# Kernel tuning notes

Measured on AMD Instinct MI355X. Metric: run time of the kernel, lower is better.

## Reference

```python
"""Four-layer hybrid bidirectional encoder trunk.

Layer pattern (DEPTH=4): [A+B] -> [C] -> [A+B] -> [C], each token-mixer sub-layer
followed by a ConvFFN channel mixer.
  A: windowed grouped-query attention (|t-s|<=128) with per-head sink logit, banded blocks.
  B: LongNet-style dilated sliding-window attention, head groups (w,d) in
     {(128,1),(512,4),(2048,16)}, keys gathered by stride, group outputs merged by
     softmax-denominator weights.
  C: differential attention (two softmax maps, learned lambda, per-head RMSNorm).
All softmax heads use ALiBi (-m_h*|t-s|). Every sub-layer: sandwich RMSNorm with
adaLN shift/scale (pre) and gate (post) from the conditioning vector c.

Inputs: x (BATCH, SEQ, D_MODEL), c (BATCH, D_MODEL) + stacked per-layer parameters.
Output: (BATCH, SEQ, D_MODEL).
"""
import math
import jax
import jax.numpy as jnp
from jax import lax

D_MODEL = 2048
BATCH = 2
SEQ = 4096
DEPTH = 4

HEAD_DIM = 128
N_MIX_HEADS = D_MODEL // HEAD_DIM
A_Q_HEADS = N_MIX_HEADS // 4
A_KV_HEADS = max(1, A_Q_HEADS // 2)
A_GROUP = A_Q_HEADS // A_KV_HEADS
A_RADIUS = 128
B_PAIRS = ((128, 1), (512, 4), (2048, 16))
B_N_GROUPS = len(B_PAIRS)
B_HEADS_PER_GROUP = (N_MIX_HEADS - A_Q_HEADS) // B_N_GROUPS
B_KV_HEADS = B_HEADS_PER_GROUP
AB_IN_WIDTH = HEAD_DIM * (A_Q_HEADS + 2 * A_KV_HEADS + B_N_GROUPS * B_HEADS_PER_GROUP + 2 * B_KV_HEADS)
AB_OUT_WIDTH = HEAD_DIM * (A_Q_HEADS + B_HEADS_PER_GROUP)
C_HEADS = D_MODEL // (2 * HEAD_DIM)
C_IN_WIDTH = 3 * D_MODEL
D_FF = (D_MODEL * 43 // 16 + 127) // 128 * 128
CONV_WIDTH = 3
QBLOCK = 128
EPS = 1e-6
NEG_INF = -1e30
N_EVEN = (DEPTH + 1) // 2
N_ODD = DEPTH // 2


def rms_norm(x, g):
    xf = x.astype(jnp.float32)
    y = xf * lax.rsqrt(jnp.mean(xf * xf, axis=-1, keepdims=True) + EPS)
    return (y * g.astype(jnp.float32)).astype(x.dtype)


def alibi_slopes(n):
    return 2.0 ** (-8.0 * jnp.arange(1, n + 1, dtype=jnp.float32) / n)


def banded_attention(q, k, v, radius, slopes, step, sink=None):
    """Bidirectional band attention |i-j|<=radius in blocks of `radius` queries.
    q: (Z, L, Hk, G, Dh); k, v: (Z, L, Hk, Dh); slopes/sink: (Hk, G).
    ALiBi distance = step*|i-j|. Returns out (Z, L, Hk, G, Dh), log-denominator (Z, L, Hk, G)."""
    z, length, hk, g, dh = q.shape
    nb = -(-length // radius)
    pad = nb * radius - length
    qb = jnp.pad(q, ((0, 0), (0, pad), (0, 0), (0, 0), (0, 0))).reshape(z, nb, radius, hk, g, dh)
    kv_pad = ((0, 0), (radius, radius + pad), (0, 0), (0, 0))

    def windows(t):
        tb = jnp.pad(t, kv_pad).reshape(z, nb + 2, radius, hk, dh)
        return jnp.concatenate([tb[:, :-2], tb[:, 1:-1], tb[:, 2:]], axis=2)

    kw, vw = windows(k), windows(v)
    s = jnp.einsum('znqhgd,znkhd->znhgqk', qb, kw).astype(jnp.float32) * (dh ** -0.5)
    qpos = jnp.arange(nb * radius).reshape(nb, radius)
    kpos = jnp.arange(nb)[:, None] * radius - radius + jnp.arange(3 * radius)[None, :]
    dist = jnp.abs(kpos[:, None, :] - qpos[:, :, None])
    valid = (dist <= radius) & (kpos >= 0)[:, None, :] & (kpos < length)[:, None, :]
    bias = -(slopes.astype(jnp.float32)[None, :, :, None, None]
             * (step * dist).astype(jnp.float32)[:, None, None])
    s = jnp.where(valid[:, None, None], s + bias, NEG_INF)
    m = s.max(axis=-1)
    if sink is not None:
        sk = sink.astype(jnp.float32)[None, None, :, :, None]
        m = jnp.maximum(m, sk)
    p = jnp.exp(s - m[..., None])
    den = p.sum(axis=-1)
    if sink is not None:
        den = den + jnp.exp(sk - m)
    o = jnp.einsum('znhgqk,znkhd->znqhgd', p.astype(v.dtype), vw).astype(jnp.float32)
    den_t = jnp.transpose(den, (0, 1, 4, 2, 3))
    lse_t = jnp.transpose(m + jnp.log(den), (0, 1, 4, 2, 3))
    o = (o / den_t[..., None]).reshape(z, nb * radius, hk, g, dh)[:, :length]
    lse = lse_t.reshape(z, nb * radius, hk, g)[:, :length]
    return o.astype(q.dtype), lse


def fold_stride(t, d):
    b, s = t.shape[0], t.shape[1]
    rest = t.shape[2:]
    t = jnp.moveaxis(t.reshape((b, s // d, d) + rest), 2, 1)
    return t.reshape((b * d, s // d) + rest)


def unfold_stride(t, d, b):
    l = t.shape[1]
    rest = t.shape[2:]
    t = jnp.moveaxis(t.reshape((b, d, l) + rest), 1, 2)
    return t.reshape((b, l * d) + rest)


def local_dilated_mixer(h, w_in, w_out, sink):
    """Mixers A and B as parallel head groups of one combined projection."""
    b, s, _ = h.shape
    proj = h @ w_in
    sizes = [A_Q_HEADS * HEAD_DIM, A_KV_HEADS * HEAD_DIM, A_KV_HEADS * HEAD_DIM,
             B_N_GROUPS * B_HEADS_PER_GROUP * HEAD_DIM, B_KV_HEADS * HEAD_DIM, B_KV_HEADS * HEAD_DIM]
    idx = [sum(sizes[:i + 1]) for i in range(len(sizes) - 1)]
    qa, ka, va, qb, kb, vb = jnp.split(proj, idx, axis=-1)
    slopes = alibi_slopes(N_MIX_HEADS)

    qa = qa.reshape(b, s, A_KV_HEADS, A_GROUP, HEAD_DIM)
    ka = ka.reshape(b, s, A_KV_HEADS, HEAD_DIM)
    va = va.reshape(b, s, A_KV_HEADS, HEAD_DIM)
    oa, _ = banded_attention(qa, ka, va, A_RADIUS, slopes[:A_Q_HEADS].reshape(A_KV_HEADS, A_GROUP), 1,
                             sink=sink.reshape(A_KV_HEADS, A_GROUP))
    oa = oa.reshape(b, s, A_Q_HEADS * HEAD_DIM)

    qb = qb.reshape(b, s, B_N_GROUPS, B_HEADS_PER_GROUP, HEAD_DIM)
    kb = kb.reshape(b, s, B_KV_HEADS, HEAD_DIM)
    vb = vb.reshape(b, s, B_KV_HEADS, HEAD_DIM)
    outs, lses = [], []
    for gi, (window, dil) in enumerate(B_PAIRS):
        radius = window // (2 * dil)
        start = A_Q_HEADS + gi * B_HEADS_PER_GROUP
        sl = slopes[start:start + B_HEADS_PER_GROUP][:, None]
        o, lse = banded_attention(fold_stride(qb[:, :, gi], dil)[:, :, :, None, :],
                                  fold_stride(kb, dil), fold_stride(vb, dil), radius, sl, dil)
        outs.append(unfold_stride(o[:, :, :, 0], dil, b))
        lses.append(unfold_stride(lse[..., 0], dil, b))
    wts = jax.nn.softmax(jnp.stack(lses, axis=0), axis=0)
    ob = jnp.sum(wts[..., None] * jnp.stack(outs, axis=0).astype(jnp.float32), axis=0)
    ob = ob.astype(h.dtype).reshape(b, s, B_HEADS_PER_GROUP * HEAD_DIM)
    return jnp.concatenate([oa, ob], axis=-1) @ w_out


def diff_attention(h, w_in, w_out, lam_params, subln_g, lambda_init):
    """Mixer C: dense bidirectional differential attention, swept in query blocks."""
    b, s, _ = h.shape
    q, k, v = jnp.split(h @ w_in, 3, axis=-1)
    q = q.reshape(b, s, C_HEADS, 2, HEAD_DIM)
    k = k.reshape(b, s, C_HEADS, 2, HEAD_DIM)
    v = v.reshape(b, s, C_HEADS, 2 * HEAD_DIM)
    lp = lam_params.astype(jnp.float32)
    lam = jnp.exp(jnp.sum(lp[0] * lp[1])) - jnp.exp(jnp.sum(lp[2] * lp[3])) + lambda_init
    slopes = alibi_slopes(C_HEADS)
    nb = s // QBLOCK
    qblocks = jnp.moveaxis(q.reshape(b, nb, QBLOCK, C_HEADS, 2, HEAD_DIM), 1, 0)
    kpos = jnp.arange(s)
    scale = HEAD_DIM ** -0.5

    def block(args):
        qblk, start = args
        sc = jnp.einsum('bqhjd,bkhjd->bhjqk', qblk, k).astype(jnp.float32) * scale
        qpos = start + jnp.arange(QBLOCK)
        dist = jnp.abs(qpos[:, None] - kpos[None, :]).astype(jnp.float32)
        sc = sc - slopes[None, :, None, None, None] * dist
        a = jax.nn.softmax(sc, axis=-1)
        attn = a[:, :, 0] - lam * a[:, :, 1]
        return jnp.einsum('bhqk,bkhe->bqhe', attn.astype(v.dtype), v)

    o = lax.map(block, (qblocks, jnp.arange(nb) * QBLOCK))
    o = jnp.moveaxis(o, 0, 1).reshape(b, s, C_HEADS, 2 * HEAD_DIM)
    o = rms_norm(o, subln_g) * (1.0 - lambda_init)
    return o.reshape(b, s, D_MODEL) @ w_out


def conv_ffn(h, w_up, conv_w, conv_b, w_down):
    """Gated MLP with centred depthwise conv (width 3) on the activated branch."""
    gate, up = jnp.split(h @ w_up, 2, axis=-1)
    gp = jnp.pad(gate, ((0, 0), (1, 1), (0, 0)))
    gate = gp[:, :-2] * conv_w[0] + gp[:, 1:-1] * conv_w[1] + gp[:, 2:] * conv_w[2] + conv_b
    return (jax.nn.gelu(gate, approximate=True) * up) @ w_down


def setup_inputs(seed: int = 0) -> dict:
    key = jax.random.key(seed)
    ks = jax.random.split(key, 16)

    def nrm(k, shape, scale):
        return jax.random.normal(k, shape, jnp.float32) * scale

    return {
        "x": nrm(ks[0], (BATCH, SEQ, D_MODEL), 1.0),
        "c": nrm(ks[1], (BATCH, D_MODEL), 1.0),
        "ada_w": nrm(ks[2], (DEPTH, D_MODEL, 6 * D_MODEL), D_MODEL ** -0.5),
        "ada_b": nrm(ks[3], (DEPTH, 6 * D_MODEL), 0.02),
        "norm_g": 1.0 + nrm(ks[4], (DEPTH, 4, D_MODEL), 0.02),
        "ab_w_in": nrm(ks[5], (N_EVEN, D_MODEL, AB_IN_WIDTH), D_MODEL ** -0.5),
        "ab_w_out": nrm(ks[6], (N_EVEN, AB_OUT_WIDTH, D_MODEL), AB_OUT_WIDTH ** -0.5),
        "a_sink": nrm(ks[7], (N_EVEN, A_Q_HEADS), 0.5),
        "c_w_in": nrm(ks[8], (N_ODD, D_MODEL, C_IN_WIDTH), D_MODEL ** -0.5),
        "c_w_out": nrm(ks[9], (N_ODD, D_MODEL, D_MODEL), D_MODEL ** -0.5),
        "c_lambda": nrm(ks[10], (N_ODD, 4, HEAD_DIM), 0.1),
        "c_subln_g": 1.0 + nrm(ks[11], (N_ODD, 2 * HEAD_DIM), 0.02),
        "ffn_w_up": nrm(ks[12], (DEPTH, D_MODEL, 2 * D_FF), D_MODEL ** -0.5),
        "ffn_conv_w": nrm(ks[13], (DEPTH, CONV_WIDTH, D_FF), CONV_WIDTH ** -0.5),
        "ffn_conv_b": nrm(ks[14], (DEPTH, D_FF), 0.02),
        "ffn_w_down": nrm(ks[15], (DEPTH, D_FF, D_MODEL), D_FF ** -0.5),
    }


def reference(x, c, ada_w, ada_b, norm_g, ab_w_in, ab_w_out, a_sink, c_w_in, c_w_out,
              c_lambda, c_subln_g, ffn_w_up, ffn_conv_w, ffn_conv_b, ffn_w_down):
    cond = jax.nn.silu(c)
    for layer in range(DEPTH):
        mod = cond @ ada_w[layer] + ada_b[layer]
        sh1, sc1, g1, sh2, sc2, g2 = [m[:, None, :] for m in jnp.split(mod, 6, axis=-1)]
        h = rms_norm(x, norm_g[layer, 0]) * (1.0 + sc1) + sh1
        j = layer // 2
        if layer % 2 == 0:
            y = local_dilated_mixer(h, ab_w_in[j], ab_w_out[j], a_sink[j])
        else:
            lambda_init = 0.8 - 0.6 * math.exp(-0.3 * layer)
            y = diff_attention(h, c_w_in[j], c_w_out[j], c_lambda[j], c_subln_g[j], lambda_init)
        x = x + g1 * rms_norm(y, norm_g[layer, 1])
        h = rms_norm(x, norm_g[layer, 2]) * (1.0 + sc2) + sh2
        y = conv_ffn(h, ffn_w_up[layer], ffn_conv_w[layer], ffn_conv_b[layer], ffn_w_down[layer])
        x = x + g2 * rms_norm(y, norm_g[layer, 3])
    return x
```

## Files before the change

### kernel.hip

```cpp
#include <hip/hip_runtime.h>
#include <cstdio>
#include <cstdint>
namespace pg8 {
#define PG8_LAS __attribute__((address_space(3)))
typedef unsigned short bf16_t;
typedef short bf16x8 __attribute__((ext_vector_type(8)));
typedef float f32x4 __attribute__((ext_vector_type(4)));
typedef unsigned u32x4 __attribute__((ext_vector_type(4)));
constexpr int BM = 256, BK = 64, HALF = 128, HTB = HALF * BK * 2  , STAGE_BYTES = 8 * HTB, NXCD = 8, WGM = 8;

__host__ __device__ __forceinline__ int lds_byte(int r, int c) { const int st = (r >> 4) * 2 + (c >> 5), rr = r & 15, cc = c & 31, ob = rr * 64 + cc * 2; return st * 1024 + (ob ^ (((ob >> 9) & 1) << 5)); }
__host__ __device__ __forceinline__ void stage_rc(int b, int& R, int& C) { const int st = b / 1024, sb = b % 1024, swz = sb ^ (((sb >> 9) & 1) << 5); R = (st >> 1) * 16 + swz / 64; C = (st & 1) * 32 + (swz % 64) / 2; }
__host__ __device__ __forceinline__ int perm32(int rho) { const int n = rho >> 4, i = rho & 15; return 8 * (i >> 2) + 4 * n + (i & 3); }

struct Unit { int pm, pn; };
struct Gemm { const bf16_t* A; const bf16_t* Bt; int M, N, K; };

struct StaticOrder {
    int nM, nN, nwg, G, c;
    __host__ __device__ void init(int M, int N, int G_, int c_) { nM = M / BM; nN = N / BM; nwg = nM * nN; G = G_; c = c_; }
    __host__ __device__ bool next(int i, Unit& u) const {
        const long L = (long)i * G + c; if (L >= nwg) return false;
        int wgid = (int)L; { const int q = nwg / NXCD, r = nwg % NXCD, xcd = wgid % NXCD, off = wgid / NXCD; wgid = (xcd < r ? xcd * (q + 1) : r * (q + 1) + (xcd - r) * q) + off; }
        const int nig = WGM * nN, gid = wgid / nig, fm = gid * WGM, gsz = (nM - fm) < WGM ? (nM - fm) : WGM;
        u.pm = fm + ((wgid % nig) % gsz); u.pn = (wgid % nig) / gsz; return true;
    }
    __device__ __forceinline__ void a_ready(const Unit&) const {}
    __device__ __forceinline__ void done(const Unit&) const {}
};

__device__ __forceinline__ unsigned cvt_pk_bf16(float lo, float hi) { unsigned r; asm volatile("v_cvt_pk_bf16_f32 %0, %1, %2" : "=v"(r) : "v"(lo), "v"(hi)); return r; }
typedef float f32x2 __attribute__((ext_vector_type(2)));
__device__ __forceinline__ f32x2 gelu_pk(f32x2 v) {
    const f32x2 av = __builtin_elementwise_abs(v), d = av * 0.2316418882f + 1.0f;
    f32x2 t; t.x = __builtin_amdgcn_rcpf(d.x); t.y = __builtin_amdgcn_rcpf(d.y);
    f32x2 q = t * 0.5307027145f + (-0.7265760135f); q = q * t + 0.7107068705f; q = q * t + (-0.142248368f); q = q * t + 0.127414796f; q = q * t;
    const f32x2 s = (v * v) * (-0.72134752044f);
    f32x2 e; e.x = __builtin_amdgcn_exp2f(s.x); e.y = __builtin_amdgcn_exp2f(s.y);
    const f32x2 m = v * (q * e), r = v - m;
    f32x2 o; o.x = v.x < 0.f ? m.x : r.x; o.y = v.y < 0.f ? m.y : r.y; return o;
}

template <int ACT  > struct EpiBf16 {
    static constexpr bool PERM = true, AFTER_DRAIN = false; static_assert(ACT == 0 || ACT == 1, "EpiBf16: ACT is 0 (none) or 1 (gelu_pk)");
    bf16_t* O; int ldc; const float* bias; int split_cols; size_t split_stride; float scale0;
    __device__ __forceinline__ void operator()(const f32x4 (&acc)[2][2][4][2], const Unit& u, int wr, int wc, int fr, int fq) const {
        const int row0 = u.pm * BM + wr * 64 + fr; int colt = u.pn * BM; bf16_t* base = O;
        float sc = 1.f; if (split_cols) { const int t = colt / split_cols; base += (size_t)t * split_stride; colt -= t * split_cols; if (t == 0) sc = scale0; }
        const int col0 = colt + wc * 32 + 8 * fq, bcol0 = u.pn * BM + wc * 32 + 8 * fq;
        f32x4 bv[2][2];
#pragma unroll
        for (int bj = 0; bj < 2; ++bj)
#pragma unroll
            for (int n = 0; n < 2; ++n) bv[bj][n] = bias ? *(const f32x4*)(bias + bcol0 + bj * HALF + 4 * n) : (f32x4){0.f, 0.f, 0.f, 0.f};
#pragma unroll
        for (int ai = 0; ai < 2; ++ai)
#pragma unroll
            for (int m = 0; m < 4; ++m) { bf16_t* rowp = base + (size_t)(row0 + ai * HALF + m * 16) * ldc + col0;
#pragma unroll
                for (int bj = 0; bj < 2; ++bj) { f32x4 v0 = acc[ai][bj][m][0] + bv[bj][0], v1 = acc[ai][bj][m][1] + bv[bj][1];
                    if (ACT == 1) { f32x2 a = gelu_pk((f32x2){v0[0], v0[1]}), b = gelu_pk((f32x2){v0[2], v0[3]}), c = gelu_pk((f32x2){v1[0], v1[1]}), d = gelu_pk((f32x2){v1[2], v1[3]});
                        v0 = (f32x4){a.x, a.y, b.x, b.y}; v1 = (f32x4){c.x, c.y, d.x, d.y}; }
                    v0 = v0 * sc; v1 = v1 * sc; u32x4 w; w.x = cvt_pk_bf16(v0[0], v0[1]); w.y = cvt_pk_bf16(v0[2], v0[3]); w.z = cvt_pk_bf16(v1[0], v1[1]); w.w = cvt_pk_bf16(v1[2], v1[3]);
                    *(u32x4*)(rowp + bj * HALF) = w; } }
    }
};
struct EpiF32 {
    static constexpr bool PERM = false, AFTER_DRAIN = false;
    float* C; int ldc; const float* bias;
    __device__ __forceinline__ void operator()(const f32x4 (&acc)[2][2][4][2], const Unit& u, int wr, int wc, int fr, int fq) const {
        const int row0 = u.pm * BM + wr * 64 + fr, col0 = u.pn * BM + wc * 32 + 4 * fq;
        f32x4 bv[2][2];
#pragma unroll
        for (int bj = 0; bj < 2; ++bj)
#pragma unroll
            for (int n = 0; n < 2; ++n) bv[bj][n] = bias ? *(const f32x4*)(bias + col0 + bj * HALF + n * 16) : (f32x4){0.f, 0.f, 0.f, 0.f};
#pragma unroll
        for (int ai = 0; ai < 2; ++ai)
#pragma unroll
            for (int m = 0; m < 4; ++m) { float* rowp = C + (size_t)(row0 + ai * HALF + m * 16) * ldc + col0;
#pragma unroll
                for (int bj = 0; bj < 2; ++bj)
#pragma unroll
                    for (int n = 0; n < 2; ++n) *(f32x4*)(rowp + bj * HALF + n * 16) = acc[ai][bj][m][n] + bv[bj][n]; }
    }
};

template <int CTRL> __device__ __forceinline__ float dpp_mov(float x) { return __builtin_bit_cast(float, __builtin_amdgcn_mov_dpp(__builtin_bit_cast(int, x), CTRL, 0xf, 0xf, true)); }
template <int CTRL> __device__ __forceinline__ float dpp_upd(float old, float x) { return __builtin_bit_cast(float, __builtin_amdgcn_update_dpp(__builtin_bit_cast(int, old), __builtin_bit_cast(int, x), CTRL, 0xf, 0xf, false)); }
__device__ __forceinline__ float gelu_tanh_mul(float v, float up) {
    const float e = __builtin_amdgcn_exp2f(v * fmaf(v * v, -0.10294324f, -2.3022082f));
    return v * up * __builtin_amdgcn_rcpf(1.f + e);
}
struct EpiAct {
    static constexpr bool PERM = true, AFTER_DRAIN = false;
    bf16_t* ACT; int dff; const float* cw; const float* cb; float* HG; float* HU; PG8_LAS float* bnd;
    __device__ __forceinline__ void operator()(const f32x4 (&acc)[2][2][4][2], const Unit& u, int wr, int wc, int fr, int fq) const {
        const int chl = wc * 32 + 8 * fq, ch = u.pn * 128 + chl;
        if (fr == 0) {
#pragma unroll
            for (int ai = 0; ai < 2; ++ai) { PG8_LAS float* p = bnd + ((2 * ai + wr) * 2 + 0) * 128 + chl; *(PG8_LAS f32x4*)p = acc[ai][0][0][0]; *(PG8_LAS f32x4*)(p + 4) = acc[ai][0][0][1]; } }
        if (fr == 15) {
#pragma unroll
            for (int ai = 0; ai < 2; ++ai) { PG8_LAS float* p = bnd + ((2 * ai + wr) * 2 + 1) * 128 + chl; *(PG8_LAS f32x4*)p = acc[ai][0][3][0]; *(PG8_LAS f32x4*)(p + 4) = acc[ai][0][3][1]; } }
        if (wr == 0 && fr <= 1) { float* p = HG + ((size_t)u.pm * 4 + fr) * dff + ch; *(f32x4*)p = acc[0][0][0][0]; *(f32x4*)(p + 4) = acc[0][0][0][1];
            if (fr == 0) { float* q = HU + ((size_t)u.pm * 2 + 0) * dff + ch; *(f32x4*)q = acc[0][1][0][0]; *(f32x4*)(q + 4) = acc[0][1][0][1]; } }
        if (wr == 1 && fr >= 14) { float* p = HG + ((size_t)u.pm * 4 + 2 + (fr - 14)) * dff + ch; *(f32x4*)p = acc[1][0][3][0]; *(f32x4*)(p + 4) = acc[1][0][3][1];
            if (fr == 15) { float* q = HU + ((size_t)u.pm * 2 + 1) * dff + ch; *(f32x4*)q = acc[1][1][3][0]; *(f32x4*)(q + 4) = acc[1][1][3][1]; } }
        f32x4 w0[2], w1[2], w2[2], bb[2];
#pragma unroll
        for (int n = 0; n < 2; ++n) { w0[n] = *(const f32x4*)(cw + ch + 4 * n); w1[n] = *(const f32x4*)(cw + dff + ch + 4 * n); w2[n] = *(const f32x4*)(cw + 2 * dff + ch + 4 * n); bb[n] = *(const f32x4*)(cb + ch + 4 * n); }
        asm volatile("s_waitcnt lgkmcnt(0)" ::: "memory"); __builtin_amdgcn_s_barrier(); asm volatile("" ::: "memory");
        f32x4 bp[2][2], bn[2][2];
#pragma unroll
        for (int ai = 0; ai < 2; ++ai) { const int c = 2 * ai + wr;
#pragma unroll
            for (int n = 0; n < 2; ++n) {
                bp[ai][n] = c > 0 ? *(const PG8_LAS f32x4*)(bnd + ((c - 1) * 2 + 1) * 128 + chl + 4 * n) : (f32x4){0.f, 0.f, 0.f, 0.f};
                bn[ai][n] = c < 3 ? *(const PG8_LAS f32x4*)(bnd + ((c + 1) * 2 + 0) * 128 + chl + 4 * n) : (f32x4){0.f, 0.f, 0.f, 0.f}; } }
        const int row0 = u.pm * BM + wr * 64 + fr;
#pragma unroll
        for (int ai = 0; ai < 2; ++ai)
#pragma unroll
            for (int m = 0; m < 4; ++m) {
                unsigned pk[4];
#pragma unroll
                for (int n = 0; n < 2; ++n) { float r[4];
#pragma unroll
                    for (int i = 0; i < 4; ++i) {
                        const float g = acc[ai][0][m][n][i];
                        const float oldp = (m == 0) ? bp[ai][n][i] : dpp_mov<0x121>(acc[ai][0][m == 0 ? 0 : m - 1][n][i]);
                        const float gp = dpp_upd<0x111>(oldp, g);
                        const float oldn = (m == 3) ? bn[ai][n][i] : dpp_mov<0x12F>(acc[ai][0][m == 3 ? 3 : m + 1][n][i]);
                        const float gn = dpp_upd<0x101>(oldn, g);
                        const float a = fmaf(w0[n][i], gp, fmaf(w1[n][i], g, fmaf(w2[n][i], gn, bb[n][i])));
                        r[i] = gelu_tanh_mul(a, acc[ai][1][m][n][i]);
                    }
                    pk[2 * n] = cvt_pk_bf16(r[0], r[1]); pk[2 * n + 1] = cvt_pk_bf16(r[2], r[3]); }
                u32x4 w; w.x = pk[0]; w.y = pk[1]; w.z = pk[2]; w.w = pk[3];
                *(u32x4*)(ACT + (size_t)(row0 + ai * HALF + m * 16) * dff + ch) = w;
            }
    }
};
template <class Epi, class Sched, bool ALIGN_EPI = false, bool SP2 = false>
__device__ __forceinline__ void gemm_phase(PG8_LAS unsigned char* lds, const Gemm g, const Sched& S, const Epi& E) {
    int tid_ = threadIdx.x; asm volatile("" : "+v"(tid_));
    const int tid = tid_, wid = __builtin_amdgcn_readfirstlane(tid >> 6), lane = tid & 63, wr = wid >> 2, wc = wid & 3, fr = lane & 15, fq = lane >> 4;
    const int K = g.K, nt = K / BK;
    unsigned voffA[2], voffB[2];
#pragma unroll
    for (int i = 0; i < 2; ++i) { int R, C; stage_rc(tid * 16 + i * 8192, R, C); const int Rb = Epi::PERM ? ((R & ~31) + perm32(R & 31)) : R;
        voffA[i] = (unsigned)(R * K + C) * 2u; voffB[i] = (unsigned)(Rb * K + C) * 2u; }
    const size_t kstep = (size_t)(BK * 2);
    const size_t hstep = (size_t)HALF * K * 2;
    const size_t tstep = 2 * hstep;
    const unsigned ldsw = (unsigned)wid * 1024u;
    const int aoff = lds_byte(wr * 64 + fr, fq * 8), boff = lds_byte(wc * 32 + fr, fq * 8);
#define PG8_SA(b, h) (((b) * 2 + (h)) * HTB)
#define PG8_SB(b, h) ((4 + (b) * 2 + (h)) * HTB)
#define PG8_STAGE(bufoff, gbase, voff) do { _Pragma("unroll") for (int _i = 0; _i < 2; ++_i) \
        __builtin_amdgcn_global_load_lds((const unsigned*)((const char*)(gbase) + (voff)[_i]), (PG8_LAS unsigned*)(lds + (bufoff) + ldsw + _i * 8192), 16, 0, 0); } while (0)
#define PG8_LDA(dst, b, h) do { _Pragma("unroll") for (int m = 0; m < 4; ++m) _Pragma("unroll") for (int k = 0; k < 2; ++k) dst[m][k] = *(const PG8_LAS bf16x8*)(lds + PG8_SA(b, h) + aoff + m * 2048 + k * 1024); } while (0)
#define PG8_LDB(dst, b, h) do { _Pragma("unroll") for (int n = 0; n < 2; ++n) _Pragma("unroll") for (int k = 0; k < 2; ++k) dst[n][k] = *(const PG8_LAS bf16x8*)(lds + PG8_SB(b, h) + boff + n * 2048 + k * 1024); } while (0)
#define PG8_MMA(ai, bj, At, Bt) do { __builtin_amdgcn_s_setprio(1); _Pragma("unroll") for (int m = 0; m < 4; ++m) _Pragma("unroll") for (int n = 0; n < 2; ++n) _Pragma("unroll") for (int k = 0; k < 2; ++k) \
        acc[ai][bj][m][n] = __builtin_amdgcn_mfma_f32_16x16x32_bf16(Bt[n][k], At[m][k], acc[ai][bj][m][n], 0, 0, 0); __builtin_amdgcn_s_setprio(0); } while (0)
#define PG8_WAIT_V(n) asm volatile("s_waitcnt vmcnt(" #n ")" ::: "memory")
#define PG8_WAIT_L(n) asm volatile("s_waitcnt lgkmcnt(" #n ")" ::: "memory")
#define PG8_BAR __builtin_amdgcn_s_barrier()
#define PG8_SCHED __builtin_amdgcn_sched_barrier(0)
    Unit cur, nxt; int ui = 0;
    if (!S.next(0, cur)) return;
    f32x4 acc[2][2][4][2];
#pragma unroll
    for (int a = 0; a < 2; ++a)
#pragma unroll
        for (int b = 0; b < 2; ++b)
#pragma unroll
            for (int m = 0; m < 4; ++m)
#pragma unroll
                for (int n = 0; n < 2; ++n) acc[a][b][m][n] = (f32x4){0.f, 0.f, 0.f, 0.f};
    bf16x8 At[4][2], B0[2][2], B1[2][2];
    const char* cA = (const char*)g.A + (size_t)cur.pm * tstep; const char* cB = (const char*)g.Bt + (size_t)cur.pn * tstep;
    S.a_ready(cur);
    if constexpr (SP2) {
        PG8_STAGE(PG8_SB(0, 0), cB, voffB); PG8_STAGE(PG8_SB(0, 1), cB + hstep, voffB); PG8_STAGE(PG8_SA(0, 0), cA, voffA); PG8_STAGE(PG8_SA(0, 1), cA + hstep, voffA);
        if (wr == 1) PG8_BAR;
        PG8_WAIT_V(2); PG8_BAR;
        PG8_STAGE(PG8_SB(1, 0), cB + kstep, voffB); PG8_STAGE(PG8_SA(1, 0), cA + kstep, voffA); PG8_STAGE(PG8_SB(1, 1), cB + hstep + kstep, voffB);
        PG8_WAIT_V(6); PG8_BAR;
    } else {
        PG8_STAGE(PG8_SB(0, 0), cB, voffB); PG8_STAGE(PG8_SA(0, 0), cA, voffA); PG8_STAGE(PG8_SB(0, 1), cB + hstep, voffB); PG8_STAGE(PG8_SA(0, 1), cA + hstep, voffA);
        if (wr == 1) PG8_BAR;
        PG8_WAIT_V(4); PG8_BAR;
        PG8_STAGE(PG8_SB(1, 0), cB + kstep, voffB); PG8_STAGE(PG8_SA(1, 0), cA + kstep, voffA); PG8_STAGE(PG8_SB(1, 1), cB + hstep + kstep, voffB);
        PG8_WAIT_V(6); PG8_BAR;
    }
    for (;;) {
        const bool has_next = S.next(ui + 1, nxt);
        const char* nA = has_next ? (const char*)g.A + (size_t)nxt.pm * tstep : cA; const char* nB = has_next ? (const char*)g.Bt + (size_t)nxt.pn * tstep : cB;
        for (int t = 0; t < nt; t += 2) {
            const bool last = (t == nt - 2);
            const char* a1 = cA + (size_t)(t + 1) * kstep;
            const char* a2 = last ? nA : cA + (size_t)(t + 2) * kstep; const char* b2 = last ? nB : cB + (size_t)(t + 2) * kstep;
            const char* a3 = a2 + kstep; const char* b3 = b2 + kstep;
            if (last && has_next) S.a_ready(nxt);
            if constexpr (SP2) {
            PG8_LDB(B0, 0, 0); PG8_LDB(B1, 0, 1); PG8_SCHED; PG8_LDA(At, 0, 0); PG8_STAGE(PG8_SA(1, 1), a1 + hstep, voffA);
            PG8_WAIT_V(8); PG8_WAIT_L(0); PG8_BAR; PG8_MMA(0, 0, At, B0); PG8_MMA(0, 1, At, B1); PG8_BAR; PG8_SCHED;
            PG8_LDA(At, 0, 1); PG8_STAGE(PG8_SB(0, 0), b2, voffB); PG8_STAGE(PG8_SB(0, 1), b2 + hstep, voffB); PG8_STAGE(PG8_SA(0, 0), a2, voffA);
            PG8_WAIT_V(8); PG8_WAIT_L(0); PG8_BAR; PG8_MMA(1, 0, At, B0); PG8_MMA(1, 1, At, B1); PG8_BAR; PG8_SCHED;
            PG8_LDB(B0, 1, 0); PG8_LDB(B1, 1, 1); PG8_SCHED; PG8_LDA(At, 1, 0); PG8_STAGE(PG8_SA(0, 1), a2 + hstep, voffA);
            PG8_WAIT_V(8); PG8_WAIT_L(0); PG8_BAR; PG8_MMA(0, 0, At, B0); PG8_MMA(0, 1, At, B1); PG8_BAR; PG8_SCHED;
            PG8_LDA(At, 1, 1); PG8_STAGE(PG8_SB(1, 0), b3, voffB); PG8_STAGE(PG8_SB(1, 1), b3 + hstep, voffB); PG8_STAGE(PG8_SA(1, 0), a3, voffA);
            PG8_WAIT_V(8); PG8_WAIT_L(0); PG8_BAR; PG8_MMA(1, 0, At, B0); PG8_MMA(1, 1, At, B1); PG8_BAR; PG8_SCHED;
            } else {
            PG8_LDB(B0, 0, 0); PG8_SCHED; PG8_LDA(At, 0, 0); PG8_STAGE(PG8_SA(1, 1), a1 + hstep, voffA);
            PG8_WAIT_L(8); PG8_BAR; PG8_WAIT_L(0); PG8_MMA(0, 0, At, B0); PG8_BAR; PG8_SCHED;
            PG8_LDB(B1, 0, 1); PG8_STAGE(PG8_SB(0, 0), b2, voffB);
            PG8_BAR; PG8_WAIT_L(0); PG8_MMA(0, 1, At, B1); PG8_BAR;
            PG8_LDA(At, 0, 1); PG8_STAGE(PG8_SA(0, 0), a2, voffA);
            PG8_BAR; PG8_WAIT_L(0); PG8_MMA(1, 0, At, B0); PG8_BAR; PG8_SCHED;
            PG8_STAGE(PG8_SB(0, 1), b2 + hstep, voffB);
            PG8_WAIT_V(6); PG8_BAR; PG8_MMA(1, 1, At, B1); PG8_BAR;
            PG8_LDB(B0, 1, 0); PG8_SCHED; PG8_LDA(At, 1, 0); PG8_STAGE(PG8_SA(0, 1), a2 + hstep, voffA);
            PG8_WAIT_L(8); PG8_BAR; PG8_WAIT_L(0); PG8_MMA(0, 0, At, B0); PG8_BAR; PG8_SCHED;
            PG8_LDB(B1, 1, 1); PG8_STAGE(PG8_SB(1, 0), b3, voffB);
            PG8_BAR; PG8_WAIT_L(0); PG8_MMA(0, 1, At, B1); PG8_BAR;
            PG8_LDA(At, 1, 1); PG8_STAGE(PG8_SA(1, 0), a3, voffA);
            PG8_BAR; PG8_WAIT_L(0); PG8_MMA(1, 0, At, B0); PG8_BAR; PG8_SCHED;
            PG8_STAGE(PG8_SB(1, 1), b3 + hstep, voffB);
            PG8_WAIT_V(6); PG8_BAR; PG8_MMA(1, 1, At, B1); PG8_BAR;
            }
        }
        if constexpr (ALIGN_EPI) { if (wr == 0) PG8_BAR; }
        if constexpr (!Epi::AFTER_DRAIN) { E(acc, cur, wr, wc, fr, fq); S.done(cur); }
        if (!has_next) break;
#pragma unroll
        for (int a = 0; a < 2; ++a)
#pragma unroll
            for (int b = 0; b < 2; ++b)
#pragma unroll
                for (int m = 0; m < 4; ++m)
#pragma unroll
                    for (int n = 0; n < 2; ++n) acc[a][b][m][n] = (f32x4){0.f, 0.f, 0.f, 0.f};
        cur = nxt; cA = nA; cB = nB; ++ui;
        if constexpr (ALIGN_EPI) { if (wr == 1) PG8_BAR; }
    }
    PG8_WAIT_V(0);
    if constexpr (!ALIGN_EPI) { if (wr == 0) PG8_BAR; }
    PG8_BAR;
    if constexpr (Epi::AFTER_DRAIN) { E.fused(acc, cur, wr, wc, fr, fq, lds, wid, lane); S.done(cur); }
#undef PG8_SA
#undef PG8_SB
#undef PG8_STAGE
#undef PG8_LDA
#undef PG8_LDB
#undef PG8_MMA
#undef PG8_WAIT_V
#undef PG8_WAIT_L
#undef PG8_BAR
#undef PG8_SCHED
}
}
namespace att {
typedef unsigned short bf16;
using bf16x8 = __attribute__((ext_vector_type(8))) short;
using s16x4  = __attribute__((ext_vector_type(4))) short;
using f32x16 = __attribute__((ext_vector_type(16))) float;
using u32x4  = __attribute__((ext_vector_type(4))) unsigned;
constexpr int   D = 128, NW = 8, QBLK = 32, KVBLK = 64;
constexpr float SCALE = 0.088388347648318440f;
constexpr float THR = 8.f;
constexpr int SHM_V = KVBLK * D * 2, SHM_K = KVBLK * D * 2, SHM_ATTN = 2 * SHM_V + 2 * SHM_K + NW * 64 * 4;
constexpr float MASKED = -1e30f, M_INIT = -1e28f;
#define KSWZ(row, colB) ((row) * 256 + ((colB) ^ (((row) & 7) << 4)))
#define SBAR() __builtin_amdgcn_sched_barrier(0)
__device__ __forceinline__ int crow(int r, int hi) { return (r & 3) + 8 * (r >> 2) + 4 * hi; }
__device__ __forceinline__ unsigned cvtpk(float lo, float hi) {
  unsigned r; asm volatile("v_cvt_pk_bf16_f32 %0, %1, %2" : "=v"(r) : "v"(lo), "v"(hi)); return r;
}
__device__ __forceinline__ void partialSM(f32x16& p0, f32x16& p1, float& m_reg, float& mn, float& alpha) {
  constexpr float C = SCALE * 1.4426950408889634f;
  float pmax = p0[0];
#pragma unroll
  for (int r = 1; r < 16; ++r) pmax = fmaxf(pmax, p0[r]);
#pragma unroll
  for (int r = 0; r < 16; ++r) pmax = fmaxf(pmax, p1[r]);
  { auto rr = __builtin_amdgcn_permlane32_swap(__float_as_uint(pmax), __float_as_uint(pmax), false, false);
    pmax = fmaxf(__uint_as_float(rr[0]), __uint_as_float(rr[1])); }
  if (__builtin_expect(__all(pmax - m_reg <= THR / SCALE), 1)) { mn = m_reg; alpha = 1.f; }
  else { mn = fmaxf(m_reg, pmax); alpha = __builtin_amdgcn_exp2f((m_reg - mn) * C); m_reg = mn; }
  float mnC = -mn * C;
#pragma unroll
  for (int r = 0; r < 16; ++r) p0[r] = fmaf(p0[r], C, mnC);
#pragma unroll
  for (int r = 0; r < 16; ++r) p1[r] = fmaf(p1[r], C, mnC);
#pragma unroll
  for (int r = 0; r < 16; ++r) p0[r] = __builtin_amdgcn_exp2f(p0[r]);
}
__device__ __forceinline__ void finishSM(f32x16& p0, f32x16& p1, float alpha, float& l_reg, bf16x8& pa0, bf16x8& pa1, bf16x8& pa2, bf16x8& pa3) {
#pragma unroll
  for (int r = 0; r < 16; ++r) p1[r] = __builtin_amdgcn_exp2f(p1[r]);
  float ps = 0;
#pragma unroll
  for (int r = 0; r < 16; ++r) ps += p0[r];
#pragma unroll
  for (int r = 0; r < 16; ++r) ps += p1[r];
  { auto rr = __builtin_amdgcn_permlane32_swap(__float_as_uint(ps), __float_as_uint(ps), false, false);
    ps = __uint_as_float(rr[0]) + __uint_as_float(rr[1]); }
  l_reg = l_reg * alpha + ps;
#define PK4(P, BASE, OUT) do { unsigned a0 = cvtpk(P[BASE + 0], P[BASE + 1]), a1 = cvtpk(P[BASE + 2], P[BASE + 3]);   \
    unsigned b0 = cvtpk(P[BASE + 4], P[BASE + 5]), b1 = cvtpk(P[BASE + 6], P[BASE + 7]);                              \
    auto r0 = __builtin_amdgcn_permlane32_swap(a0, b0, false, false); auto r1 = __builtin_amdgcn_permlane32_swap(a1, b1, false, false); \
    u32x4 w = {r0[0], r1[0], r0[1], r1[1]}; OUT = *reinterpret_cast<bf16x8*>(&w); } while (0)
  PK4(p0, 0, pa0); PK4(p0, 8, pa1); PK4(p1, 0, pa2); PK4(p1, 8, pa3);
#undef PK4
}
template <bool BAND>
__device__ __forceinline__ void qkt(f32x16& p0, f32x16& p1, const bf16* Ks, const bf16x8* qr, int r32, int hi, float dq, float kf0, float nsl, float radius, float Lf, int side) {
  if (!BAND && side != 0) {
    const float ns = side > 0 ? nsl : -nsl, t = ns * dq;
#pragma unroll
    for (int r = 0; r < 16; ++r) { const float c0 = (float)((r & 3) + 8 * (r >> 2)); p0[r] = fmaf(ns, -c0, t); p1[r] = fmaf(ns, -(c0 + 32.f), t); }
  } else
#pragma unroll
  for (int r = 0; r < 16; ++r) {
    const float c0 = (float)((r & 3) + 8 * (r >> 2));
    const float d0 = dq - c0, d1 = dq - (c0 + 32.f);
    float b0 = nsl * fabsf(d0), b1 = nsl * fabsf(d1);
    if (BAND) {
      const float ka = kf0 + c0, kb = kf0 + (c0 + 32.f);
      const bool v0 = (fabsf(d0) <= radius) && (ka >= 0.f) && (ka < Lf);
      const bool v1 = (fabsf(d1) <= radius) && (kb >= 0.f) && (kb < Lf);
      b0 = v0 ? b0 : MASKED; b1 = v1 ? b1 : MASKED;
    }
    p0[r] = b0; p1[r] = b1;
  }
#pragma unroll
  for (int d0 = 0; d0 < 8; ++d0) { int cb = (d0 * 16 + hi * 8) * 2;
    bf16x8 b0 = *reinterpret_cast<const bf16x8*>((const char*)Ks + KSWZ(r32, cb));
    bf16x8 b1 = *reinterpret_cast<const bf16x8*>((const char*)Ks + KSWZ(32 + r32, cb));
    p0 = __builtin_amdgcn_mfma_f32_32x32x16_bf16(b0, qr[d0], p0, 0, 0, 0);
    p1 = __builtin_amdgcn_mfma_f32_32x32x16_bf16(b1, qr[d0], p1, 0, 0, 0); }
}
__device__ __forceinline__ int v_st(int k, int c) { const int kk = (k & ~0xC) | ((k & 4) << 1) | ((k & 8) >> 1); return ((kk >> 3) * 4 + (c >> 5)) * 512 + ((kk & 7) * 32 + (c & 31)) * 2; }
__device__ __forceinline__ int v_rd_base(int lane) { return ((lane & 3) << 3) | (((lane >> 2) & 3) << 6) | (((lane >> 4) & 1) << 5) | (((lane >> 5) & 1) << 8); }
constexpr int v_rd_off(int d0, int ks, int half) { return d0 * 512 + ks * 4096 + half * 2048; }
template <int OFF> __device__ __forceinline__ s16x4 tr_read(int vb) {
  s16x4 r; asm volatile("ds_read_b64_tr_b16 %0, %1 offset:%2" : "=&v"(r) : "v"(vb), "i"(OFF) : "memory"); return r;
}
template <int D0> __device__ __forceinline__ void pv_one(f32x16& od, int vb, bf16x8 pa0, bf16x8 pa1, bf16x8 pa2, bf16x8 pa3) {
  const s16x4 l0 = tr_read<v_rd_off(D0, 0, 0)>(vb), h0 = tr_read<v_rd_off(D0, 0, 1)>(vb), l1 = tr_read<v_rd_off(D0, 1, 0)>(vb), h1 = tr_read<v_rd_off(D0, 1, 1)>(vb);
  const s16x4 l2 = tr_read<v_rd_off(D0, 2, 0)>(vb), h2 = tr_read<v_rd_off(D0, 2, 1)>(vb), l3 = tr_read<v_rd_off(D0, 3, 0)>(vb), h3 = tr_read<v_rd_off(D0, 3, 1)>(vb);
  asm volatile("s_waitcnt lgkmcnt(0)" ::: "memory"); SBAR();
#define PK(L, H) (bf16x8){L[0], L[1], L[2], L[3], H[0], H[1], H[2], H[3]}
  od = __builtin_amdgcn_mfma_f32_32x32x16_bf16(pa0, PK(l0, h0), od, 0, 0, 0);
  od = __builtin_amdgcn_mfma_f32_32x32x16_bf16(pa1, PK(l1, h1), od, 0, 0, 0);
  od = __builtin_amdgcn_mfma_f32_32x32x16_bf16(pa2, PK(l2, h2), od, 0, 0, 0);
  od = __builtin_amdgcn_mfma_f32_32x32x16_bf16(pa3, PK(l3, h3), od, 0, 0, 0);
#undef PK
}
__device__ __forceinline__ void pv_d0(f32x16* o, int vb, bf16x8 pa0, bf16x8 pa1, bf16x8 pa2, bf16x8 pa3) {
  pv_one<0>(o[0], vb, pa0, pa1, pa2, pa3); pv_one<1>(o[1], vb, pa0, pa1, pa2, pa3); pv_one<2>(o[2], vb, pa0, pa1, pa2, pa3); pv_one<3>(o[3], vb, pa0, pa1, pa2, pa3);
}

#define ATT_GAS __attribute__((address_space(1)))
struct UnitArgs {
  const ATT_GAS bf16* Q; long ldq;
  const ATT_GAS bf16* K; const ATT_GAS bf16* V; long ldk;
  int q0, L, kt0, nt;
  float nsl, radius, m_init, l_init;
  ATT_GAS float* Of; ATT_GAS bf16* Ob; long ldo;
  ATT_GAS float* lse; long ldl;
};

template <bool BAND, int SDEPTH>
__device__ __forceinline__ void attn_unit(const UnitArgs& a_in, char* lds) {
  UnitArgs a = a_in;
  asm volatile("" : "+s"(a.Q), "+s"(a.ldq), "+s"(a.K), "+s"(a.V), "+s"(a.ldk));
  asm volatile("" : "+s"(a.q0), "+s"(a.L), "+s"(a.kt0), "+s"(a.nt));
  asm volatile("" : "+s"(a.Of), "+s"(a.Ob), "+s"(a.ldo), "+s"(a.lse), "+s"(a.ldl));
  int tid_ = threadIdx.x; asm volatile("" : "+v"(tid_));
  const int tid = tid_, wid = tid >> 6, lane = tid & 63, r32 = lane & 31, hi = lane >> 5;
  bf16* V_lds = (bf16*)lds; bf16* K_lds = (bf16*)(lds + 2 * SHM_V);
  float* ws = (float*)(lds + 2 * SHM_V + 2 * SHM_K) + wid * 64; float* li_l = ws; float* al_l = ws + 32;
  float m_reg = a.m_init, l_reg = a.l_init; f32x16 o[4] = {}; bf16x8 qr[8];
  const ATT_GAS bf16* Qw = a.Q + (long)(wid * QBLK + r32) * a.ldq + hi * 8;
#pragma unroll
  for (int d0 = 0; d0 < 8; ++d0) qr[d0] = *reinterpret_cast<const ATT_GAS bf16x8*>(Qw + d0 * 16);
  const int sr = tid >> 4, sc = (tid & 15) * 8, vst0 = v_st(sr, sc), vst1 = v_st(32 + sr, sc);
  const int vb0 = (int)(uintptr_t)V_lds + v_rd_base(lane);
  const float qf = (float)(a.q0 + wid * QBLK + r32), Lf = (float)a.L, nsl = a.nsl, radius = a.radius;
  const int Lm1 = a.L - 1, kt0 = a.kt0, qw0 = a.q0 + __builtin_amdgcn_readfirstlane(wid) * QBLK;
  const ATT_GAS bf16* Kp = a.K; const ATT_GAS bf16* Vp = a.V; const long ldk = a.ldk;
  struct { bf16x8 vs0, vs1, ks0, ks1; } sr_[SDEPTH];
  const unsigned lofs = (unsigned)((sr * ldk + sc) * 2);
  const ATT_GAS char* Kc = (const ATT_GAS char*)Kp; const ATT_GAS char* Vc = (const ATT_GAS char*)Vp; const long ldk32 = 32 * ldk * 2, ldk64 = 64 * ldk * 2;
#define SLOAD(i, t) do { if constexpr (BAND) { const int k0_ = (kt0 + (t)) * KVBLK; int ra_ = k0_ + sr, rb_ = k0_ + 32 + sr;                   \
    ra_ = ra_ < 0 ? 0 : (ra_ > Lm1 ? Lm1 : ra_); rb_ = rb_ < 0 ? 0 : (rb_ > Lm1 ? Lm1 : rb_);                                          \
    sr_[i].vs0 = *reinterpret_cast<const ATT_GAS bf16x8*>(&Vp[(long)ra_ * ldk + sc]); sr_[i].vs1 = *reinterpret_cast<const ATT_GAS bf16x8*>(&Vp[(long)rb_ * ldk + sc]); \
    sr_[i].ks0 = *reinterpret_cast<const ATT_GAS bf16x8*>(&Kp[(long)ra_ * ldk + sc]); sr_[i].ks1 = *reinterpret_cast<const ATT_GAS bf16x8*>(&Kp[(long)rb_ * ldk + sc]); } \
  else { const long tb_ = (long)(kt0 + (t)) * ldk64;                                                                                       \
    sr_[i].vs0 = *reinterpret_cast<const ATT_GAS bf16x8*>(Vc + tb_ + lofs); sr_[i].vs1 = *reinterpret_cast<const ATT_GAS bf16x8*>(Vc + tb_ + ldk32 + lofs); \
    sr_[i].ks0 = *reinterpret_cast<const ATT_GAS bf16x8*>(Kc + tb_ + lofs); sr_[i].ks1 = *reinterpret_cast<const ATT_GAS bf16x8*>(Kc + tb_ + ldk32 + lofs); } } while (0)
#define SWRITE(b, i) do { *(bf16x8*)((char*)V_lds + (b) * SHM_V + vst0) = sr_[i].vs0;          \
    *(bf16x8*)((char*)V_lds + (b) * SHM_V + vst1) = sr_[i].vs1; int kc = sc * 2;               \
    *(bf16x8*)((char*)K_lds + (b) * SHM_K + KSWZ(sr, kc)) = sr_[i].ks0;                       \
    *(bf16x8*)((char*)K_lds + (b) * SHM_K + KSWZ(32 + sr, kc)) = sr_[i].ks1; } while (0)
#define SWAIT() do { if constexpr (SDEPTH == 2) asm volatile("s_waitcnt vmcnt(4)" ::: "memory"); else asm volatile("s_waitcnt vmcnt(0)" ::: "memory"); } while (0)
#define RESC(al) do { if (__any((al) < 1.f)) { if (hi == 0) al_l[r32] = (al); asm volatile("s_waitcnt lgkmcnt(0)" ::: "memory"); \
    _Pragma("unroll") for (int d = 0; d < 4; ++d) _Pragma("unroll") for (int r = 0; r < 16; ++r) o[d][r] *= al_l[crow(r, hi)]; } } while (0)
#define QKT(PA, PB, buf, t) do { const int k0_ = (kt0 + (t)) * KVBLK; const float kf0_ = (float)(k0_ + 4 * hi); \
    const int side_ = (k0_ + KVBLK - 1 < qw0) ? 1 : ((k0_ > qw0 + QBLK - 1) ? -1 : 0); \
    qkt<BAND>(PA, PB, (bf16*)((char*)K_lds + (buf) * SHM_K), qr, r32, hi, qf - kf0_, kf0_, nsl, radius, Lf, side_); } while (0)
  f32x16 pA0, pA1, pB0, pB1; float mnA, mnB, alA, alB; bf16x8 pa0, pa1, pa2, pa3; const int NT = a.nt;
  constexpr int SE = 0, SO = SDEPTH - 1;
  SLOAD(SE, 0); asm volatile("s_waitcnt vmcnt(0)" ::: "memory"); SWRITE(0, SE); __syncthreads();
  QKT(pA0, pA1, 0, 0); partialSM(pA0, pA1, m_reg, mnA, alA);
  SLOAD(SO, 1); if constexpr (SDEPTH == 2) { if (2 < NT) SLOAD(SE, 2); }
  SWAIT(); SWRITE(1, SO); __syncthreads();
  for (int j = 1; j + 1 < NT; j += 2) {
    SBAR(); QKT(pB0, pB1, 1, j);
    finishSM(pA0, pA1, alA, l_reg, pa0, pa1, pa2, pa3); SBAR();
    SLOAD(SO, j + SDEPTH); SBAR();
    pv_d0(o, vb0, pa0, pa1, pa2, pa3); partialSM(pB0, pB1, m_reg, mnB, alB);
    __syncthreads(); SWAIT(); SWRITE(0, SE);
    RESC(alB); __syncthreads();
    SBAR(); QKT(pA0, pA1, 0, j + 1);
    finishSM(pB0, pB1, alB, l_reg, pa0, pa1, pa2, pa3); SBAR();
    if (SDEPTH == 1 || j + 3 < NT) SLOAD(SE, j + 1 + SDEPTH); SBAR();
    pv_d0(o, vb0 + (int)SHM_V, pa0, pa1, pa2, pa3); partialSM(pA0, pA1, m_reg, mnA, alA);
    __syncthreads(); SWAIT(); SWRITE(1, SO);
    RESC(alA); __syncthreads();
  }
  SBAR(); QKT(pB0, pB1, 1, NT - 1);
  finishSM(pA0, pA1, alA, l_reg, pa0, pa1, pa2, pa3); SBAR();
  pv_d0(o, vb0, pa0, pa1, pa2, pa3); partialSM(pB0, pB1, m_reg, mnB, alB);
  __syncthreads(); RESC(alB);
  finishSM(pB0, pB1, alB, l_reg, pa0, pa1, pa2, pa3); SBAR();
  pv_d0(o, vb0 + (int)SHM_V, pa0, pa1, pa2, pa3);
  if (hi == 0) li_l[r32] = l_reg; asm volatile("s_waitcnt lgkmcnt(0)" ::: "memory");
  float rli[16];
#pragma unroll
  for (int r = 0; r < 16; ++r) rli[r] = __builtin_amdgcn_rcpf(li_l[crow(r, hi)]);
  if (a.Of) {
    ATT_GAS float* Ow = a.Of + (long)(wid * QBLK) * a.ldo;
#pragma unroll
    for (int r = 0; r < 16; ++r) { const int orow = crow(r, hi);
#pragma unroll
      for (int d0 = 0; d0 < 4; ++d0) Ow[(long)orow * a.ldo + d0 * 32 + r32] = o[d0][r] * rli[r]; }
  } else {
    ATT_GAS bf16* Ow = a.Ob + (long)(wid * QBLK) * a.ldo;
#pragma unroll
    for (int r = 0; r < 16; ++r) { const int orow = crow(r, hi);
#pragma unroll
      for (int d0 = 0; d0 < 4; ++d0) { const float v = o[d0][r] * rli[r]; Ow[(long)orow * a.ldo + d0 * 32 + r32] = (bf16)(cvtpk(v, v) & 0xffffu); } }
  }
  if (a.lse && hi == 0) a.lse[(long)(wid * QBLK + r32) * a.ldl] = m_reg * SCALE + __logf(l_reg);
  __syncthreads();
#undef SLOAD
#undef SWRITE
#undef SWAIT
#undef RESC
#undef QKT
}
#undef KSWZ
#undef SBAR
}
constexpr int DM = 2048, BATCH = 2, SEQ = 4096, DEPTH = 4, M = BATCH * SEQ;
constexpr int AB_IN = 3584, AB_OUT = 1024, C_IN = 6144, DFF = 5504, UPW = 2 * DFF, MODW = 6 * DM;
constexpr float EPS = 1e-6f;
constexpr int NWAVES = 8;
constexpr size_t MiB = 1u << 20;
constexpr size_t WS_CTL = 0, CTL_ZERO_BYTES = 2 * MiB;
constexpr size_t WS_MOD = 2 * MiB;
constexpr size_t WS_PART = 3 * MiB;
constexpr size_t WS_NRM = 12 * MiB;
constexpr size_t WS_WABIN = 16 * MiB;
constexpr size_t WS_WABOUT = 44 * MiB;
constexpr size_t WS_WCIN = 52 * MiB;
constexpr size_t WS_WCOUT = 100 * MiB;
constexpr size_t WS_WUP = 116 * MiB;
constexpr size_t WS_WDOWN = 288 * MiB;
constexpr size_t WS_H = 376 * MiB;
constexpr size_t WS_PROJ = 408 * MiB;
constexpr size_t WS_ATT = 504 * MiB;
constexpr size_t WS_LSE = WS_ATT + 64 * MiB;
constexpr size_t WS_O = 632 * MiB;
constexpr size_t WS_Y = 664 * MiB;
constexpr size_t WS_HG = 728 * MiB;
constexpr size_t WS_HU = 732 * MiB;
constexpr size_t WS_ACT = 900 * MiB;
constexpr size_t WS_END = 986 * MiB;
static_assert(WS_PART + (size_t)DEPTH * 16 * BATCH * MODW * 4 <= WS_WABIN, "ws map");
static_assert(WS_WABIN + (size_t)2 * AB_IN * DM * 2 <= WS_WABOUT && WS_WABOUT + (size_t)2 * DM * AB_OUT * 2 <= WS_WCIN, "ws map");
static_assert(WS_WCIN + (size_t)2 * C_IN * DM * 2 <= WS_WCOUT && WS_WCOUT + (size_t)2 * DM * DM * 2 <= WS_WUP, "ws map");
static_assert(WS_WUP + (size_t)4 * UPW * DM * 2 <= WS_WDOWN && WS_WDOWN + (size_t)4 * DM * DFF * 2 <= WS_H, "ws map");
static_assert(WS_H + (size_t)M * DM * 2 <= WS_PROJ && WS_PROJ + (size_t)M * C_IN * 2 <= WS_ATT && WS_ATT + (size_t)2 * M * DM * 4 <= WS_O, "ws map");
static_assert(WS_ATT + (size_t)3 * M * 512 * 4 <= WS_LSE && WS_LSE + (size_t)3 * M * 4 * 4 <= WS_O, "ws map");
static_assert(WS_O + (size_t)M * DM * 2 <= WS_Y && WS_Y + (size_t)M * DM * 4 <= WS_HG && WS_HG + (size_t)(M / 256) * 4 * DFF * 4 <= WS_HU && WS_HU + (size_t)(M / 256) * 2 * DFF * 4 <= WS_ACT && WS_ACT + (size_t)M * DFF * 2 <= WS_END, "ws map");
constexpr int CW_BAR = 4096;
constexpr int RING_OFF = 0, RING_BYTES = 131072;
constexpr int LDSCTL_OFF = RING_BYTES, MISC_OFF = LDSCTL_OFF + 320, BND_OFF = LDSCTL_OFF + 1024;
constexpr int LDS_BYTES = 147456;
static_assert(att::SHM_ATTN <= RING_BYTES, "attention LDS fits the ring region");

#define GAS __attribute__((address_space(1)))
#define LAS __attribute__((address_space(3)))
typedef unsigned short bf16;
typedef unsigned v4u __attribute__((ext_vector_type(4)));
typedef unsigned v2u __attribute__((ext_vector_type(2)));
typedef float f32x4 __attribute__((ext_vector_type(4)));
typedef GAS unsigned gu32;
#define LDS_WAIT() asm volatile("s_waitcnt lgkmcnt(0)" ::: "memory")
__device__ __forceinline__ unsigned pk2(float lo, float hi) { unsigned r; asm volatile("v_cvt_pk_bf16_f32 %0, %1, %2" : "=v"(r) : "v"(lo), "v"(hi)); return r; }
__device__ __forceinline__ float bf_lo(unsigned w) { return __uint_as_float(w << 16); }
__device__ __forceinline__ float bf_hi(unsigned w) { return __uint_as_float(w & 0xffff0000u); }
#define XB_TMO      128
#define XB_XCNT(j)  (256  + 64 * (j))
#define XB_XSUB(j)  (1280 + 64 * (j))
#define XB_XGEN(j)  (2304 + 64 * (j))
#define XB_TOP      3328
#define XB_TOPGEN   3392
#define XCD_BAR_WORDS 3456
#define XB_SPIN_CAP (1u << 18)

__device__ __forceinline__ unsigned xb_ld(unsigned* p)              { return __hip_atomic_load(p, __ATOMIC_RELAXED, __HIP_MEMORY_SCOPE_AGENT); }
__device__ __forceinline__ unsigned xb_add(unsigned* p, unsigned v) { return __hip_atomic_fetch_add(p, v, __ATOMIC_RELAXED, __HIP_MEMORY_SCOPE_AGENT); }
__device__ __forceinline__ unsigned xb_xcc_id() { return (unsigned)__builtin_amdgcn_s_getreg((3 << 11) | 20) & 0xFu; }
#define XB_SPIN(cond, bar) do { unsigned _sp = 0; while (cond) { __builtin_amdgcn_s_sleep(1); \
    if ((++_sp & 255u) == 0u) { if (xb_ld(&(bar)[XB_TMO])) break; if (_sp > XB_SPIN_CAP) { atomicAdd(&(bar)[XB_TMO], 1u); break; } } } } while (0)

struct XcdBarrier {
    unsigned* bar; unsigned x;
    volatile LAS unsigned* st;
};

__device__ __forceinline__ XcdBarrier xcd_barrier_post(unsigned* bar, volatile LAS unsigned* st) {
    XcdBarrier b; b.bar = bar; b.x = xb_xcc_id(); b.st = st;
    if (threadIdx.x == 0) (void)xb_add(&bar[XB_XCNT(b.x)], 1u);
    return b;
}
__device__ __forceinline__ void xcd_barrier_complete(unsigned* bar, unsigned x, unsigned& nloc, unsigned& nx) {
    const unsigned G = gridDim.x * gridDim.y * gridDim.z;
    unsigned sum, cnt, mine, sp = 0u;
    for (;;) {
        sum = 0u; cnt = 0u; mine = 0u;
#pragma unroll
        for (unsigned j = 0; j < 16; ++j) { const unsigned c = xb_ld(&bar[XB_XCNT(j)]); sum += c; cnt += (c > 0u) ? 1u : 0u; mine = (j == x) ? c : mine; }
        if (sum == G) break;
        __builtin_amdgcn_s_sleep(1);
        if ((++sp & 255u) == 0u) { if (xb_ld(&bar[XB_TMO])) break; if (sp > XB_SPIN_CAP) { atomicAdd(&bar[XB_TMO], 1u); break; } }
    }
    nloc = mine > 0u ? mine : 1u; nx = cnt > 0u ? cnt : 1u;
}

__device__ __forceinline__ void xcd_barrier(const XcdBarrier& b) {
    asm volatile("s_waitcnt vmcnt(0)" ::: "memory");
    __syncthreads();
    if (threadIdx.x == 0) {
        unsigned* bar = b.bar;
        __builtin_amdgcn_s_waitcnt(0);
        unsigned nloc = b.st[0], nx = b.st[1];
        if (nloc == 0u) { xcd_barrier_complete(bar, b.x, nloc, nx); b.st[0] = nloc; b.st[1] = nx; }
        const unsigned old = xb_add(&bar[XB_XSUB(b.x)], 1u);
        const unsigned gen = old / nloc;
        if (old + 1u == (gen + 1u) * nloc) {
            __builtin_amdgcn_fence(__ATOMIC_RELEASE, "agent");
            asm volatile("s_waitcnt vmcnt(0)" ::: "memory");
            const unsigned og = xb_add(&bar[XB_TOP], 1u);
            const unsigned tg = og / nx;
            if (og + 1u == (tg + 1u) * nx) xb_add(&bar[XB_TOPGEN], 1u);
            else XB_SPIN(xb_ld(&bar[XB_TOPGEN]) == tg, bar);
            __builtin_amdgcn_fence(__ATOMIC_ACQUIRE, "agent");
            xb_add(&bar[XB_XGEN(b.x)], 1u);
            asm volatile("s_waitcnt vmcnt(0)" ::: "memory");
        } else {
            XB_SPIN(xb_ld(&bar[XB_XGEN(b.x)]) == gen, bar);
            __builtin_amdgcn_fence(__ATOMIC_ACQUIRE, "agent");
            asm volatile("s_waitcnt vmcnt(0)" ::: "memory");
        }
    }
    __syncthreads();
}
struct Frame {
    LAS unsigned char* lds; char* ldsg;
    int tid, lane, wave, G, gw, NGW;
    const float *x, *c, *ada_w, *ada_b, *norm_g, *ab_w_in, *ab_w_out, *a_sink, *c_w_in, *c_w_out, *c_lambda, *c_subln_g, *w_up, *conv_w, *conv_b, *w_down;
    float* out; unsigned char* ws;
};
#define PHASE_IDS() int tid = threadIdx.x; asm volatile("" : "+v"(tid)); const int lane = tid & 63, wave = __builtin_amdgcn_readfirstlane(tid >> 6), gw = (int)blockIdx.x * NWAVES + wave; (void)lane; (void)gw
__device__ __forceinline__ float wave_sum(float v) {
#pragma unroll
    for (int o = 1; o < 64; o <<= 1) v += __shfl_xor(v, o);
    return v;
}
__device__ __forceinline__ void transpose_item(const float* W, int K, int N, bf16* WT, LAS float* scr, int item, int lane, int remap = 0) {
    const int nblk = N / 32, kb = item / nblk, nb = item % nblk, k0 = 64 * kb, n0 = 32 * nb;
    int d0 = n0; if (remap) { const int isup = n0 >= DFF, c0 = n0 - isup * DFF; d0 = (c0 >> 7) * 256 + isup * 128 + (c0 & 127); }
#pragma unroll 8
    for (int i = 0; i < 32; ++i) { const int kk = 2 * i + (lane >> 5); scr[kk * 33 + (lane & 31)] = W[(size_t)(k0 + kk) * N + n0 + (lane & 31)]; }
    LDS_WAIT(); asm volatile("" ::: "memory");
    const int c = lane & 7;
#pragma unroll
    for (int j = 0; j < 4; ++j) { const int n = (lane >> 3) + 8 * j; const LAS float* s = scr + (8 * c) * 33 + n;
        v4u o; o.x = pk2(s[0 * 33], s[1 * 33]); o.y = pk2(s[2 * 33], s[3 * 33]); o.z = pk2(s[4 * 33], s[5 * 33]); o.w = pk2(s[6 * 33], s[7 * 33]);
        *(GAS v4u*)(WT + (size_t)(d0 + n) * K + k0 + 8 * c) = o; }
    LDS_WAIT(); asm volatile("" ::: "memory");
}
__device__ __forceinline__ float silu_f(float v) { return v / (1.f + __expf(-v)); }

__device__ __forceinline__ void p0a_prologue(Frame& F) {
    PHASE_IDS();
    LAS float* scr = (LAS float*)(F.lds + RING_OFF + wave * 16384);
    constexpr int I_ABIN = (DM / 64) * (AB_IN / 32), I_ABOUT = (AB_OUT / 64) * (DM / 32), I_CIN = (DM / 64) * (C_IN / 32), I_COUT = (DM / 64) * (DM / 32),
                  I_UP = (DM / 64) * (UPW / 32), I_DOWN = (DFF / 64) * (DM / 32);
    constexpr int NT_ITEMS = 2 * I_ABIN + 2 * I_ABOUT + 2 * I_CIN + 2 * I_COUT + 4 * I_UP + 4 * I_DOWN;
    bf16* wabin = (bf16*)(F.ws + WS_WABIN); bf16* wabout = (bf16*)(F.ws + WS_WABOUT); bf16* wcin = (bf16*)(F.ws + WS_WCIN); bf16* wcout = (bf16*)(F.ws + WS_WCOUT);
    bf16* wup = (bf16*)(F.ws + WS_WUP); bf16* wdown = (bf16*)(F.ws + WS_WDOWN);
    for (int it = gw; it < NT_ITEMS; it += F.NGW) {
        int r = it;
        if (r < 2 * I_ABIN) { const int j = r / I_ABIN; transpose_item(F.ab_w_in + (size_t)j * DM * AB_IN, DM, AB_IN, wabin + (size_t)j * AB_IN * DM, scr, r % I_ABIN, lane); continue; } r -= 2 * I_ABIN;
        if (r < 2 * I_ABOUT) { const int j = r / I_ABOUT; transpose_item(F.ab_w_out + (size_t)j * AB_OUT * DM, AB_OUT, DM, wabout + (size_t)j * DM * AB_OUT, scr, r % I_ABOUT, lane); continue; } r -= 2 * I_ABOUT;
        if (r < 2 * I_CIN) { const int j = r / I_CIN; transpose_item(F.c_w_in + (size_t)j * DM * C_IN, DM, C_IN, wcin + (size_t)j * C_IN * DM, scr, r % I_CIN, lane); continue; } r -= 2 * I_CIN;
        if (r < 2 * I_COUT) { const int j = r / I_COUT; transpose_item(F.c_w_out + (size_t)j * DM * DM, DM, DM, wcout + (size_t)j * DM * DM, scr, r % I_COUT, lane); continue; } r -= 2 * I_COUT;
        if (r < 4 * I_UP) { const int j = r / I_UP; transpose_item(F.w_up + (size_t)j * DM * UPW, DM, UPW, wup + (size_t)j * UPW * DM, scr, r % I_UP, lane, 1); continue; } r -= 4 * I_UP;
        { const int j = r / I_DOWN; transpose_item(F.w_down + (size_t)j * DFF * DM, DFF, DM, wdown + (size_t)j * DM * DFF, scr, r % I_DOWN, lane); }
    }
    float* part = (float*)(F.ws + WS_PART);
    constexpr int NCH = MODW / 256, NKC = 16, KCH = DM / NKC;
    for (int it = gw; it < DEPTH * NCH * NKC; it += F.NGW) {
        const int kc = it % NKC, nch = (it / NKC) % NCH, l = it / (NKC * NCH), k0 = kc * KCH;
        const float c0a = silu_f(F.c[k0 + lane]), c0b = silu_f(F.c[k0 + 64 + lane]), c1a = silu_f(F.c[DM + k0 + lane]), c1b = silu_f(F.c[DM + k0 + 64 + lane]);
        const float* wp = F.ada_w + ((size_t)l * DM + k0) * MODW + nch * 256 + 4 * lane;
        f32x4 a0 = {0.f, 0.f, 0.f, 0.f}, a1 = {0.f, 0.f, 0.f, 0.f};
#pragma unroll 8
        for (int k = 0; k < 64; ++k) { const f32x4 w = *(const f32x4*)(wp + (size_t)k * MODW); const float s0 = __shfl(c0a, k), s1 = __shfl(c1a, k); a0 += w * s0; a1 += w * s1; }
#pragma unroll 8
        for (int k = 0; k < 64; ++k) { const f32x4 w = *(const f32x4*)(wp + (size_t)(64 + k) * MODW); const float s0 = __shfl(c0b, k), s1 = __shfl(c1b, k); a0 += w * s0; a1 += w * s1; }
        float* pp = part + (((size_t)l * NKC + kc) * BATCH) * MODW + nch * 256 + 4 * lane;
        *(f32x4*)pp = a0; *(f32x4*)(pp + MODW) = a1;
    }
}
__device__ __forceinline__ void p0b_modreduce(Frame& F) {
    PHASE_IDS();
    const float* part = (const float*)(F.ws + WS_PART); float* mod = (float*)(F.ws + WS_MOD);
    for (int i = blockIdx.x * (NWAVES * 64) + tid; i < DEPTH * BATCH * MODW; i += F.G * NWAVES * 64) {
        const int n = i % MODW, b = (i / MODW) % BATCH, l = i / (MODW * BATCH);
        float s = F.ada_b[l * MODW + n];
#pragma unroll
        for (int kc = 0; kc < 16; ++kc) s += part[(((size_t)l * 16 + kc) * BATCH + b) * MODW + n];
        mod[i] = s;
    }
}
__device__ __forceinline__ void rows_pre(Frame& F, const float* x, const float* ng, const float* scale, const float* shift, bf16* H) {
    PHASE_IDS();
    for (int m = gw; m < M; m += F.NGW) {
        const int b = m / SEQ; f32x4 v[8]; float ss = 0.f;
#pragma unroll
        for (int j = 0; j < 8; ++j) { v[j] = *(const f32x4*)(x + (size_t)m * DM + 4 * lane + 256 * j); ss += (v[j].x * v[j].x + v[j].y * v[j].y) + (v[j].z * v[j].z + v[j].w * v[j].w); }
        const float r = 1.f / sqrtf(wave_sum(ss) * (1.f / DM) + EPS);
#pragma unroll
        for (int j = 0; j < 8; ++j) { const int c = 4 * lane + 256 * j;
            const f32x4 g = *(const f32x4*)(ng + c), sc = *(const f32x4*)(scale + (size_t)b * MODW + c), sh = *(const f32x4*)(shift + (size_t)b * MODW + c);
            const f32x4 h = (v[j] * r) * g * (sc + 1.f) + sh;
            v2u o; o.x = pk2(h.x, h.y); o.y = pk2(h.z, h.w); *(v2u*)(H + (size_t)m * DM + c) = o; }
    }
}
__device__ __forceinline__ void rows_post(Frame& F, const bf16* Y, const float* xs, float* xd, const float* gate, const float* nga,
                                          const float* ngb, const float* scale, const float* shift, bf16* H, bool doH) {
    PHASE_IDS();
    for (int m = gw; m < M; m += F.NGW) {
        const int b = m / SEQ; f32x4 v[8]; float ss = 0.f;
#pragma unroll
        for (int j = 0; j < 8; ++j) { const v2u w = *(const v2u*)(Y + (size_t)m * DM + 4 * lane + 256 * j); v[j] = (f32x4){bf_lo(w.x), bf_hi(w.x), bf_lo(w.y), bf_hi(w.y)};
            ss += (v[j].x * v[j].x + v[j].y * v[j].y) + (v[j].z * v[j].z + v[j].w * v[j].w); }
        const float r = 1.f / sqrtf(wave_sum(ss) * (1.f / DM) + EPS); float ss2 = 0.f;
#pragma unroll
        for (int j = 0; j < 8; ++j) { const int c = 4 * lane + 256 * j;
            const f32x4 xv = *(const f32x4*)(xs + (size_t)m * DM + c), g = *(const f32x4*)(gate + (size_t)b * MODW + c), na = *(const f32x4*)(nga + c);
            v[j] = xv + g * ((v[j] * r) * na);
            ss2 += (v[j].x * v[j].x + v[j].y * v[j].y) + (v[j].z * v[j].z + v[j].w * v[j].w);
            *(f32x4*)(xd + (size_t)m * DM + c) = v[j]; }
        if (doH) {
            const float r2 = 1.f / sqrtf(wave_sum(ss2) * (1.f / DM) + EPS);
#pragma unroll
            for (int j = 0; j < 8; ++j) { const int c = 4 * lane + 256 * j;
                const f32x4 g = *(const f32x4*)(ngb + c), sc = *(const f32x4*)(scale + (size_t)b * MODW + c), sh = *(const f32x4*)(shift + (size_t)b * MODW + c);
                const f32x4 h = (v[j] * r2) * g * (sc + 1.f) + sh;
                v2u o; o.x = pk2(h.x, h.y); o.y = pk2(h.z, h.w); *(v2u*)(H + (size_t)m * DM + c) = o; }
        }
    }
}
__device__ __forceinline__ void rows_subln(Frame& F, const float* A0, const float* A1, const float* lamp, const float* sg, float lambda_init, bf16* O) {
    PHASE_IDS();
    const float l0 = lamp[lane] * lamp[128 + lane] + lamp[64 + lane] * lamp[128 + 64 + lane];
    const float l1 = lamp[256 + lane] * lamp[384 + lane] + lamp[256 + 64 + lane] * lamp[384 + 64 + lane];
    const float lam = __expf(wave_sum(l0)) - __expf(wave_sum(l1)) + lambda_init;
    const f32x4 g = *(const f32x4*)(sg + 4 * lane) * (1.f - lambda_init);
    for (int m = gw; m < M; m += F.NGW) {
#pragma unroll
        for (int j = 0; j < 8; ++j) { const size_t off = (size_t)m * DM + 4 * lane + 256 * j;
            const f32x4 d = *(const f32x4*)(A0 + off) - *(const f32x4*)(A1 + off) * lam;
            const float ss = wave_sum((d.x * d.x + d.y * d.y) + (d.z * d.z + d.w * d.w));
            const float r = 1.f / sqrtf(ss * (1.f / 256.f) + EPS);
            const f32x4 h = (d * r) * g;
            v2u o; o.x = pk2(h.x, h.y); o.y = pk2(h.z, h.w); *(v2u*)(O + off) = o; }
    }
}
__device__ __forceinline__ void rows_bmerge(Frame& F, const float* OB, const float* LSE, bf16* O) {
    PHASE_IDS();
    for (int m = gw; m < M; m += F.NGW) {
        const int hb = lane >> 4;
        const float e0 = LSE[(size_t)m * 4 + hb], e1 = LSE[((size_t)M + m) * 4 + hb], e2 = LSE[((size_t)2 * M + m) * 4 + hb];
        const float mx = fmaxf(e0, fmaxf(e1, e2));
        float w0 = __expf(e0 - mx), w1 = __expf(e1 - mx), w2 = __expf(e2 - mx); const float inv = 1.f / (w0 + w1 + w2); w0 *= inv; w1 *= inv; w2 *= inv;
        const float* p = OB + (size_t)m * 512 + 8 * lane;
        const f32x4 a0 = *(const f32x4*)p, a1 = *(const f32x4*)(p + 4);
        const f32x4 b0 = *(const f32x4*)(p + (size_t)M * 512), b1 = *(const f32x4*)(p + (size_t)M * 512 + 4);
        const f32x4 c0 = *(const f32x4*)(p + (size_t)2 * M * 512), c1 = *(const f32x4*)(p + (size_t)2 * M * 512 + 4);
        const f32x4 r0 = a0 * w0 + b0 * w1 + c0 * w2, r1 = a1 * w0 + b1 * w1 + c1 * w2;
        v4u o; o.x = pk2(r0.x, r0.y); o.y = pk2(r0.z, r0.w); o.z = pk2(r1.x, r1.y); o.w = pk2(r1.z, r1.w);
        *(v4u*)(O + (size_t)m * AB_OUT + 512 + 8 * lane) = o;
    }
}
__device__ __forceinline__ float gelu_tanh(float v) {
    const float u = 0.7978845608028654f * (v + 0.044715f * v * v * v);
    const float e = __expf(2.f * u);
    const float t = 1.f - 2.f / (e + 1.f);
    return 0.5f * v * (1.f + t);
}
__device__ __forceinline__ void phase_actfix(Frame& F, const float* cw, const float* cb, bf16* ACT) {
    PHASE_IDS();
    const float* HG = (const float*)(F.ws + WS_HG); const float* HU = (const float*)(F.ws + WS_HU);
    constexpr int NC4 = DFF / 4, NT = M / 256;
    for (int it = (int)blockIdx.x * (NWAVES * 64) + tid; it < 2 * NT * NC4; it += F.G * NWAVES * 64) {
        const int c = (it % NC4) * 4, rr = it / NC4, pm = rr >> 1, side = rr & 1;
        const f32x4 z = {0.f, 0.f, 0.f, 0.f}; f32x4 gp, gc, gn, up; size_t row;
        if (side == 0) { gp = (pm % (SEQ / 256) == 0) ? z : *(const f32x4*)(HG + ((size_t)(pm - 1) * 4 + 3) * DFF + c); gc = *(const f32x4*)(HG + ((size_t)pm * 4 + 0) * DFF + c);
            gn = *(const f32x4*)(HG + ((size_t)pm * 4 + 1) * DFF + c); up = *(const f32x4*)(HU + ((size_t)pm * 2 + 0) * DFF + c); row = (size_t)pm * 256; }
        else { gp = *(const f32x4*)(HG + ((size_t)pm * 4 + 2) * DFF + c); gc = *(const f32x4*)(HG + ((size_t)pm * 4 + 3) * DFF + c);
            gn = (pm % (SEQ / 256) == SEQ / 256 - 1) ? z : *(const f32x4*)(HG + ((size_t)(pm + 1) * 4 + 0) * DFF + c); up = *(const f32x4*)(HU + ((size_t)pm * 2 + 1) * DFF + c); row = (size_t)pm * 256 + 255; }
        const f32x4 w0 = *(const f32x4*)(cw + c), w1 = *(const f32x4*)(cw + DFF + c), w2 = *(const f32x4*)(cw + 2 * DFF + c), bb = *(const f32x4*)(cb + c);
        float r[4];
#pragma unroll
        for (int i = 0; i < 4; ++i) r[i] = pg8::gelu_tanh_mul(fmaf(w0[i], gp[i], fmaf(w1[i], gc[i], fmaf(w2[i], gn[i], bb[i]))), up[i]);
        v2u o; o.x = pk2(r[0], r[1]); o.y = pk2(r[2], r[3]); *(v2u*)(ACT + row * DFF + c) = o;
    }
}
__device__ __forceinline__ float alibi16(int i) { return exp2f(-0.5f * (float)(i + 1)); }
__device__ __forceinline__ void phase_attn_ab(Frame& F, int jl) {
    const bf16* P = (const bf16*)(F.ws + WS_PROJ); bf16* O = (bf16*)(F.ws + WS_O); float* OB = (float*)(F.ws + WS_ATT); float* LSE = (float*)(F.ws + WS_LSE);
    for (int u = blockIdx.x; u < 512; u += F.G) {
        att::UnitArgs a;
        if (u < 128) {
            const int qb = u % 16, qh = (u / 16) % 4, b = u / 64, q0 = qb * 256; const size_t row0 = (size_t)b * SEQ;
            a.Q = (const GAS bf16*)P + (row0 + q0) * AB_IN + qh * 128; a.ldq = AB_IN;
            a.K = (const GAS bf16*)P + row0 * AB_IN + 512 + (qh >> 1) * 128; a.V = (const GAS bf16*)P + row0 * AB_IN + 768 + (qh >> 1) * 128; a.ldk = AB_IN;
            a.q0 = q0; a.L = SEQ; a.kt0 = q0 / 64 - 2; a.nt = 8;
            a.nsl = -alibi16(qh) / att::SCALE; a.radius = 128.f; a.m_init = F.a_sink[jl * 4 + qh] / att::SCALE; a.l_init = 1.f;
            a.Of = nullptr; a.Ob = (GAS bf16*)O + (row0 + q0) * AB_OUT + qh * 128; a.ldo = AB_OUT; a.lse = nullptr; a.ldl = 0;
        } else {
            const int v = (u - 128) % 128, gi = (u - 128) / 128, dil = gi == 0 ? 1 : (gi == 1 ? 4 : 16), L = SEQ / dil;
            int qb, r, hb, b;
            if (gi == 0) { qb = v % 16; r = 0; hb = (v / 16) % 4; b = v / 64; }
            else if (gi == 1) { qb = v % 4; r = (v / 4) % 4; hb = (v / 16) % 4; b = v / 64; }
            else { qb = 0; r = v % 16; hb = (v / 16) % 4; b = v / 64; }
            const int q0 = qb * 256; const size_t seq0 = (size_t)b * SEQ + r, rowq = seq0 + (size_t)dil * q0;
            a.Q = (const GAS bf16*)P + rowq * AB_IN + 1024 + gi * 512 + hb * 128; a.ldq = (long)dil * AB_IN;
            a.K = (const GAS bf16*)P + seq0 * AB_IN + 2560 + hb * 128; a.V = (const GAS bf16*)P + seq0 * AB_IN + 3072 + hb * 128; a.ldk = (long)dil * AB_IN;
            a.q0 = q0; a.L = L; a.kt0 = q0 / 64 - 1; a.nt = 6;
            a.nsl = -alibi16(4 + gi * 4 + hb) * (float)dil / att::SCALE; a.radius = 64.f; a.m_init = att::M_INIT; a.l_init = 0.f;
            a.Of = (GAS float*)OB + ((size_t)gi * M + rowq) * 512 + hb * 128; a.Ob = nullptr; a.ldo = (long)dil * 512;
            a.lse = (GAS float*)LSE + ((size_t)gi * M + rowq) * 4 + hb; a.ldl = (long)dil * 4;
        }
        att::attn_unit<true, 1>(a, F.ldsg + RING_OFF);
    }
}
__device__ __forceinline__ void phase_cnorm(Frame& F) {
    PHASE_IDS();
    const bf16* P = (const bf16*)(F.ws + WS_PROJ); float* NRM = (float*)(F.ws + WS_NRM);
    for (int it = gw; it < 2048; it += F.NGW) {
        const int tile = it & 63, j = (it >> 6) & 1, h = (it >> 7) & 7, b = (it >> 10) & 1;
        const bf16* base = P + ((size_t)b * SEQ + 64 * tile + (lane >> 4)) * C_IN + h * 256 + j * 128 + (lane & 15) * 8;
        float mq = 0.f, mk = 0.f, ms = 3.0e38f;
#pragma unroll 4
        for (int i = 0; i < 16; ++i) {
            const v4u wq = *(const v4u*)(base + (size_t)(4 * i) * C_IN), wk = *(const v4u*)(base + (size_t)(4 * i) * C_IN + 2048);
            float sq = 0.f, sk = 0.f, dt = 0.f;
#pragma unroll
            for (int q = 0; q < 4; ++q) { const float a = bf_lo(wq[q]), c = bf_hi(wq[q]), e = bf_lo(wk[q]), g = bf_hi(wk[q]); sq += a * a + c * c; sk += e * e + g * g; dt += a * e + c * g; }
#pragma unroll
            for (int o = 1; o < 16; o <<= 1) { sq += __shfl_xor(sq, o); sk += __shfl_xor(sk, o); dt += __shfl_xor(dt, o); }
            mq = fmaxf(mq, sq); mk = fmaxf(mk, sk); ms = fminf(ms, dt);
        }
        mq = fmaxf(mq, __shfl_xor(mq, 16)); mq = fmaxf(mq, __shfl_xor(mq, 32)); mk = fmaxf(mk, __shfl_xor(mk, 16)); mk = fmaxf(mk, __shfl_xor(mk, 32));
        ms = fminf(ms, __shfl_xor(ms, 16)); ms = fminf(ms, __shfl_xor(ms, 32));
        if (lane == 0) { NRM[it] = sqrtf(mq); NRM[2048 + it] = sqrtf(mk); NRM[4096 + it] = att::SCALE * ms; }
    }
}
__device__ __forceinline__ void phase_attn_c(Frame& F, gu32* ctr) {
    PHASE_IDS();
    const bf16* P = (const bf16*)(F.ws + WS_PROJ); float* AT = (float*)(F.ws + WS_ATT); const float* NRM = (const float*)(F.ws + WS_NRM);
    volatile LAS unsigned* slot = (volatile LAS unsigned*)(F.lds + MISC_OFF) + 16;
    for (;;) {
        if (tid == 0) *slot = __hip_atomic_fetch_add(ctr, 1u, __ATOMIC_RELAXED, __HIP_MEMORY_SCOPE_AGENT);
        __syncthreads();
        const int i = __builtin_amdgcn_readfirstlane((int)*slot);
        __syncthreads();
        if (i >= 1024) break;
        const int h = 7 - (i >> 7), qb = i & 15, vh = (i >> 4) & 1, j = (i >> 5) & 1, b = (i >> 6) & 1, q0 = qb * 256; const size_t row0 = (size_t)b * SEQ;
        const float slope = exp2f(-(float)(h + 1));
        const float* QN = NRM + ((b * 8 + h) * 2 + j) * 64; const float* KN = QN + 2048;
        const float* SS = QN + 4096;
        const float qn = fmaxf(fmaxf(QN[4 * qb], QN[4 * qb + 1]), fmaxf(QN[4 * qb + 2], QN[4 * qb + 3]));
        const float smin = fminf(fminf(SS[4 * qb], SS[4 * qb + 1]), fminf(SS[4 * qb + 2], SS[4 * qb + 3])) - 0.05f;
        const int klo = 64 * lane, d1 = klo - (q0 + 255), d2 = q0 - (klo + 63), dmin = d1 > 0 ? d1 : (d2 > 0 ? d2 : 0);
        const float bound = att::SCALE * 1.02f * qn * KN[lane] - slope * (float)dmin;
        const unsigned long long need = __ballot((bound - smin > -25.f) || (dmin == 0));
        int t_lo = (int)__builtin_ctzll(need), t_hi = 64 - (int)__builtin_clzll(need);
        if ((t_hi - t_lo) & 1) { if (t_lo > 0) --t_lo; else ++t_hi; }
        att::UnitArgs a;
        a.Q = (const GAS bf16*)P + (row0 + q0) * C_IN + h * 256 + j * 128; a.ldq = C_IN;
        a.K = (const GAS bf16*)P + row0 * C_IN + 2048 + h * 256 + j * 128; a.V = (const GAS bf16*)P + row0 * C_IN + 4096 + h * 256 + vh * 128; a.ldk = C_IN;
        a.q0 = q0; a.L = SEQ; a.kt0 = t_lo; a.nt = t_hi - t_lo;
        a.nsl = -slope / att::SCALE; a.radius = 0.f; a.m_init = att::M_INIT; a.l_init = 0.f;
        a.Of = (GAS float*)AT + ((size_t)j * M + row0 + q0) * DM + h * 256 + vh * 128; a.Ob = nullptr; a.ldo = DM; a.lse = nullptr; a.ldl = 0;
        att::attn_unit<false, 2>(a, F.ldsg + RING_OFF);
    }
}

#ifndef ENC_DUP
#define ENC_DUP 0
#endif
#define DUP(bit) for (int rep_ = 0; rep_ < (((ENC_DUP) & (bit)) ? 2 : 1); ++rep_)
constexpr int CW_QUEUE = 8192;
struct Args { const float* in[16]; float* out; unsigned char* ws; };
__global__ void __launch_bounds__(NWAVES * 64, 2) enc_fwd(Args args) {
    extern __shared__ __attribute__((aligned(16))) unsigned char lds[];
    Frame F;
    F.lds = (LAS unsigned char*)lds; F.ldsg = (char*)lds;
    F.tid = threadIdx.x; F.lane = F.tid & 63; F.wave = __builtin_amdgcn_readfirstlane(F.tid >> 6);
    F.G = gridDim.x; F.gw = blockIdx.x * NWAVES + F.wave; F.NGW = F.G * NWAVES;
    F.x = args.in[0]; F.c = args.in[1]; F.ada_w = args.in[2]; F.ada_b = args.in[3]; F.norm_g = args.in[4]; F.ab_w_in = args.in[5]; F.ab_w_out = args.in[6]; F.a_sink = args.in[7];
    F.c_w_in = args.in[8]; F.c_w_out = args.in[9]; F.c_lambda = args.in[10]; F.c_subln_g = args.in[11]; F.w_up = args.in[12]; F.conv_w = args.in[13]; F.conv_b = args.in[14]; F.w_down = args.in[15];
    F.out = args.out; F.ws = args.ws;
    gu32* ctl = (gu32*)(F.ws + WS_CTL);
    for (int u = F.tid; u < (LDS_BYTES - LDSCTL_OFF) / 4; u += NWAVES * 64) ((LAS unsigned*)(F.lds + LDSCTL_OFF))[u] = 0u;
    __syncthreads();
    (void)xcd_barrier_post((unsigned*)(ctl + CW_BAR), (volatile LAS unsigned*)(F.lds + MISC_OFF) + 8);
#define GB() do { unsigned char* wsb_ = args.ws; asm volatile("" : "+s"(wsb_)); XcdBarrier bar_; bar_.bar = (unsigned*)(wsb_ + WS_CTL) + CW_BAR; bar_.x = xb_xcc_id(); \
        bar_.st = (volatile LAS unsigned*)(F.lds + MISC_OFF) + 8; xcd_barrier(bar_); } while (0)
    float* mod = (float*)(F.ws + WS_MOD);
    bf16* H = (bf16*)(F.ws + WS_H); bf16* PROJ = (bf16*)(F.ws + WS_PROJ); bf16* O = (bf16*)(F.ws + WS_O); bf16* Y = (bf16*)(F.ws + WS_Y);
    bf16* ACT = (bf16*)(F.ws + WS_ACT); float* AT = (float*)(F.ws + WS_ATT);

    DUP(1) p0a_prologue(F);
    GB();
    p0b_modreduce(F);
    GB();
    rows_pre(F, F.x, F.norm_g, mod + 1 * DM, mod + 0 * DM, H);
    GB();

    for (int s = 0; s < 8; ++s) {
        const int l = s >> 1, sub = s & 1, jl = l >> 1, even = !(l & 1);
        const float* modl = mod + (size_t)l * BATCH * MODW;
        if (sub == 0) {
            pg8::Gemm g; int N;
            if (even) { N = AB_IN; g.Bt = (const bf16*)(F.ws + WS_WABIN) + (size_t)jl * AB_IN * DM; } else { N = C_IN; g.Bt = (const bf16*)(F.ws + WS_WCIN) + (size_t)jl * C_IN * DM; }
            g.A = H; g.M = M; g.N = N; g.K = DM;
            pg8::StaticOrder S; S.init(M, N, F.G, (int)blockIdx.x);
            pg8::EpiBf16<0> E{PROJ, N, nullptr, 0, 0, 1.f};
            DUP(4) pg8::gemm_phase<pg8::EpiBf16<0>, pg8::StaticOrder, true, true>(F.lds + RING_OFF, g, S, E);
        } else {
            pg8::Gemm g; g.A = H; g.Bt = (const bf16*)(F.ws + WS_WUP) + (size_t)l * UPW * DM; g.M = M; g.N = UPW; g.K = DM;
            pg8::StaticOrder S; S.init(M, UPW, F.G, (int)blockIdx.x);
            pg8::EpiAct E{ACT, DFF, F.conv_w + (size_t)l * 3 * DFF, F.conv_b + (size_t)l * DFF, (float*)(F.ws + WS_HG), (float*)(F.ws + WS_HU), (LAS float*)(F.lds + BND_OFF)};
            DUP(4) pg8::gemm_phase<pg8::EpiAct, pg8::StaticOrder, true, true>(F.lds + RING_OFF, g, S, E);
        }
        GB();
        if (sub == 0) {
            if (even) { DUP(16) phase_attn_ab(F, jl); GB(); rows_bmerge(F, AT, (const float*)(F.ws + WS_LSE), O); }
            else { phase_cnorm(F); GB(); phase_attn_c(F, ctl + CW_QUEUE + 64 * jl); GB();
                rows_subln(F, AT, AT + (size_t)M * DM, F.c_lambda + (size_t)jl * 4 * 128, F.c_subln_g + (size_t)jl * 256, 0.8f - 0.6f * __expf(-0.3f * (float)l), O); }
        } else phase_actfix(F, F.conv_w + (size_t)l * 3 * DFF, F.conv_b + (size_t)l * DFF, ACT);
        GB();
        {
            pg8::Gemm g; int K;
            if (sub == 0) { if (even) { K = AB_OUT; g.Bt = (const bf16*)(F.ws + WS_WABOUT) + (size_t)jl * DM * AB_OUT; } else { K = DM; g.Bt = (const bf16*)(F.ws + WS_WCOUT) + (size_t)jl * DM * DM; } g.A = O; }
            else { K = DFF; g.Bt = (const bf16*)(F.ws + WS_WDOWN) + (size_t)l * DM * DFF; g.A = ACT; }
            g.M = M; g.N = DM; g.K = K;
            pg8::StaticOrder S; S.init(M, DM, F.G, (int)blockIdx.x);
            pg8::EpiBf16<0> E{Y, DM, nullptr, 0, 0, 1.f};
            DUP(8) pg8::gemm_phase<pg8::EpiBf16<0>, pg8::StaticOrder, false, true>(F.lds + RING_OFF, g, S, E);
        }
        GB();
        {
            const float* xs = (s == 0) ? F.x : F.out;
            if (sub == 0) rows_post(F, Y, xs, F.out, modl + 2 * DM, F.norm_g + ((size_t)l * 4 + 1) * DM, F.norm_g + ((size_t)l * 4 + 2) * DM, modl + 4 * DM, modl + 3 * DM, H, true);
            else { const int ln = l + 1 < DEPTH ? l + 1 : l; const float* modn = mod + (size_t)ln * BATCH * MODW;
                rows_post(F, Y, xs, F.out, modl + 5 * DM, F.norm_g + ((size_t)l * 4 + 3) * DM, F.norm_g + ((size_t)ln * 4 + 0) * DM, modn + 1 * DM, modn + 0 * DM, H, l + 1 < DEPTH); }
        }
        if (s < 7) GB();
    }
#undef GB
}

extern "C" void kernel_launch(void* const* d_in, const int* in_sizes, int n_in, void* d_out, int out_size, void* d_ws, size_t ws_size, hipStream_t stream) {
    static int grid = 0;
    if (grid == 0) {
        if (n_in != 16 || in_sizes[0] != M * DM || out_size != M * DM || ws_size < WS_END) { fprintf(stderr, "kernel_launch: unexpected shapes (n_in %d, in0 %d, out %d, ws %zu < %zu)\n", n_in, n_in > 0 ? in_sizes[0] : -1, out_size, ws_size, (size_t)WS_END); grid = -1; return; }
        int dev = 0, cus = 0, per_cu = 0;
        if (hipGetDevice(&dev) != hipSuccess || hipDeviceGetAttribute(&cus, hipDeviceAttributeMultiprocessorCount, dev) != hipSuccess) { grid = -1; return; }
        if (hipFuncSetAttribute((const void*)enc_fwd, hipFuncAttributeMaxDynamicSharedMemorySize, LDS_BYTES) != hipSuccess) { fprintf(stderr, "kernel_launch: hipFuncSetAttribute failed\n"); grid = -1; return; }
        if (hipOccupancyMaxActiveBlocksPerMultiprocessor(&per_cu, (const void*)enc_fwd, NWAVES * 64, LDS_BYTES) != hipSuccess || per_cu < 1) { fprintf(stderr, "kernel_launch: occupancy query says %d\n", per_cu); }
        (void)hipGetLastError();
        grid = cus;
    }
    if (grid < 0) return;
    (void)hipMemsetAsync((char*)d_ws + WS_CTL, 0, CTL_ZERO_BYTES, stream);
    Args a{};
    for (int i = 0; i < 16; ++i) a.in[i] = (const float*)d_in[i];
    a.out = (float*)d_out; a.ws = (unsigned char*)d_ws;
    hipLaunchKernelGGL(enc_fwd, dim3(grid), dim3(NWAVES * 64), LDS_BYTES, stream, a);
}
```

Before: 4.597 ms.

## Pipeline attention LDS reads, split diff-attention units, fuse actfix into down GEMM

```diff
diff --git a/kernel.hip b/kernel.hip
--- a/kernel.hip
+++ b/kernel.hip
@@ -343,6 +343,32 @@
     p0 = __builtin_amdgcn_mfma_f32_32x32x16_bf16(b0, qr[d0], p0, 0, 0, 0);
     p1 = __builtin_amdgcn_mfma_f32_32x32x16_bf16(b1, qr[d0], p1, 0, 0, 0); }
 }
+#define QK_RD(A, B, D0) do { const int ad_ = kb + kx[D0]; asm volatile("ds_read_b128 %0, %1" : "=&v"(A) : "v"(ad_) : "memory"); asm volatile("ds_read_b128 %0, %1 offset:8192" : "=&v"(B) : "v"(ad_) : "memory"); } while (0)
+#define QK_WAIT(N, A, B) asm volatile("s_waitcnt lgkmcnt(" #N ")" : "+v"(A), "+v"(B) :: "memory")
+#define QK_MM(A, B, D0) do { p0 = __builtin_amdgcn_mfma_f32_32x32x16_bf16(A, qr[D0], p0, 0, 0, 0); p1 = __builtin_amdgcn_mfma_f32_32x32x16_bf16(B, qr[D0], p1, 0, 0, 0); } while (0)
+__device__ __forceinline__ void qkt_pipe(f32x16& p0, f32x16& p1, int kb, const int (&kx)[8], const bf16x8* qr, float dq, float nsl, int side) {
+  if (side != 0) {
+    const float ns = side > 0 ? nsl : -nsl, t = ns * dq;
+#pragma unroll
+    for (int r = 0; r < 16; ++r) { const float c0 = (float)((r & 3) + 8 * (r >> 2)); p0[r] = fmaf(ns, -c0, t); p1[r] = fmaf(ns, -(c0 + 32.f), t); }
+  } else {
+#pragma unroll
+    for (int r = 0; r < 16; ++r) { const float c0 = (float)((r & 3) + 8 * (r >> 2)); p0[r] = nsl * fabsf(dq - c0); p1[r] = nsl * fabsf(dq - (c0 + 32.f)); }
+  }
+  bf16x8 a0, b0, a1, b1, a2, b2, a3, b3;
+  QK_RD(a0, b0, 0); QK_RD(a1, b1, 1); QK_RD(a2, b2, 2); QK_RD(a3, b3, 3);
+  QK_WAIT(6, a0, b0); SBAR(); QK_MM(a0, b0, 0); QK_RD(a0, b0, 4);
+  QK_WAIT(6, a1, b1); SBAR(); QK_MM(a1, b1, 1); QK_RD(a1, b1, 5);
+  QK_WAIT(6, a2, b2); SBAR(); QK_MM(a2, b2, 2); QK_RD(a2, b2, 6);
+  QK_WAIT(6, a3, b3); SBAR(); QK_MM(a3, b3, 3); QK_RD(a3, b3, 7);
+  QK_WAIT(6, a0, b0); SBAR(); QK_MM(a0, b0, 4);
+  QK_WAIT(4, a1, b1); SBAR(); QK_MM(a1, b1, 5);
+  QK_WAIT(2, a2, b2); SBAR(); QK_MM(a2, b2, 6);
+  QK_WAIT(0, a3, b3); SBAR(); QK_MM(a3, b3, 7);
+}
+#undef QK_RD
+#undef QK_WAIT
+#undef QK_MM
 __device__ __forceinline__ int v_st(int k, int c) { const int kk = (k & ~0xC) | ((k & 4) << 1) | ((k & 8) >> 1); return ((kk >> 3) * 4 + (c >> 5)) * 512 + ((kk & 7) * 32 + (c & 31)) * 2; }
 __device__ __forceinline__ int v_rd_base(int lane) { return ((lane & 3) << 3) | (((lane >> 2) & 3) << 6) | (((lane >> 4) & 1) << 5) | (((lane >> 5) & 1) << 8); }
 constexpr int v_rd_off(int d0, int ks, int half) { return d0 * 512 + ks * 4096 + half * 2048; }
@@ -363,6 +389,25 @@
 __device__ __forceinline__ void pv_d0(f32x16* o, int vb, bf16x8 pa0, bf16x8 pa1, bf16x8 pa2, bf16x8 pa3) {
   pv_one<0>(o[0], vb, pa0, pa1, pa2, pa3); pv_one<1>(o[1], vb, pa0, pa1, pa2, pa3); pv_one<2>(o[2], vb, pa0, pa1, pa2, pa3); pv_one<3>(o[3], vb, pa0, pa1, pa2, pa3);
 }
+
+#define PV_RD(F, D0) do { F##0 = tr_read<v_rd_off(D0, 0, 0)>(vb); F##1 = tr_read<v_rd_off(D0, 0, 1)>(vb); F##2 = tr_read<v_rd_off(D0, 1, 0)>(vb); F##3 = tr_read<v_rd_off(D0, 1, 1)>(vb); \
+    F##4 = tr_read<v_rd_off(D0, 2, 0)>(vb); F##5 = tr_read<v_rd_off(D0, 2, 1)>(vb); F##6 = tr_read<v_rd_off(D0, 3, 0)>(vb); F##7 = tr_read<v_rd_off(D0, 3, 1)>(vb); } while (0)
+#define PV_WAIT(N, F) asm volatile("s_waitcnt lgkmcnt(" #N ")" : "+v"(F##0), "+v"(F##1), "+v"(F##2), "+v"(F##3), "+v"(F##4), "+v"(F##5), "+v"(F##6), "+v"(F##7) :: "memory")
+#define PV_PK(L, H) (bf16x8){L[0], L[1], L[2], L[3], H[0], H[1], H[2], H[3]}
+#define PV_MM(OD, F) do { OD = __builtin_amdgcn_mfma_f32_32x32x16_bf16(pa0, PV_PK(F##0, F##1), OD, 0, 0, 0); OD = __builtin_amdgcn_mfma_f32_32x32x16_bf16(pa1, PV_PK(F##2, F##3), OD, 0, 0, 0); \
+    OD = __builtin_amdgcn_mfma_f32_32x32x16_bf16(pa2, PV_PK(F##4, F##5), OD, 0, 0, 0); OD = __builtin_amdgcn_mfma_f32_32x32x16_bf16(pa3, PV_PK(F##6, F##7), OD, 0, 0, 0); } while (0)
+__device__ __forceinline__ void pv_pipe(f32x16* o, int vb, bf16x8 pa0, bf16x8 pa1, bf16x8 pa2, bf16x8 pa3) {
+  s16x4 a0, a1, a2, a3, a4, a5, a6, a7, b0, b1, b2, b3, b4, b5, b6, b7;
+  PV_RD(a, 0);
+  PV_RD(b, 1); PV_WAIT(8, a); SBAR(); PV_MM(o[0], a);
+  PV_RD(a, 2); PV_WAIT(8, b); SBAR(); PV_MM(o[1], b);
+  PV_RD(b, 3); PV_WAIT(8, a); SBAR(); PV_MM(o[2], a);
+  PV_WAIT(0, b); SBAR(); PV_MM(o[3], b);
+}
+#undef PV_RD
+#undef PV_WAIT
+#undef PV_PK
+#undef PV_MM
 
 #define ATT_GAS __attribute__((address_space(1)))
 struct UnitArgs {
@@ -464,6 +509,193 @@
 #undef RESC
 #undef QKT
 }
+
+constexpr int PU_K0 = 0, PU_V0 = 32768, PU_PS = 98304, PU_LDS = 131072;
+struct PairArgs {
+  const ATT_GAS bf16* Q; long ldq;
+  const ATT_GAS bf16* K; const ATT_GAS bf16* V; long ldk;
+  int q0, kt0, nt;
+  float nsl;
+  ATT_GAS float* O; long ldo;
+};
+__device__ __forceinline__ void attn_pair_unit(const PairArgs& a_in, char* lds, float* xs  ) {
+  PairArgs a = a_in;
+  asm volatile("" : "+s"(a.Q), "+s"(a.ldq), "+s"(a.K), "+s"(a.V), "+s"(a.ldk));
+  asm volatile("" : "+s"(a.q0), "+s"(a.kt0), "+s"(a.nt), "+s"(a.O), "+s"(a.ldo));
+  int tid_ = threadIdx.x; asm volatile("" : "+v"(tid_));
+  const int tid = tid_, wid = tid >> 6, lane = tid & 63, r32 = lane & 31, hi = lane >> 5;
+  const int pr = __builtin_amdgcn_readfirstlane(wid & 3), role = __builtin_amdgcn_readfirstlane(wid >> 2);
+  constexpr float C = SCALE * 1.4426950408889634f;
+  float* AL = xs; float* MX = xs + 256; float* LL = xs + 512; float* FL = xs + 768;
+  f32x16 o[4] = {}; bf16x8 qr[8]; bf16x8 pa0, pa1, pa2, pa3; float l_part = 0.f;
+  pa0 = pa1 = pa2 = pa3 = bf16x8{};
+  const ATT_GAS bf16* Qw = a.Q + (long)(pr * QBLK + r32) * a.ldq + hi * 8;
+#pragma unroll
+  for (int d0 = 0; d0 < 8; ++d0) qr[d0] = *reinterpret_cast<const ATT_GAS bf16x8*>(Qw + d0 * 16);
+  const int sr = tid >> 4, sc = (tid & 15) * 8, vr = tid >> 5, vc = (tid & 31) * 8;
+  const int ksw0 = KSWZ(sr, sc * 2), ksw1 = KSWZ(32 + sr, sc * 2);
+  const int vhalf = (vc >> 7) * 16384, vcc = vc & 127;
+  const int vst[4] = {vhalf + v_st(vr, vcc), vhalf + v_st(vr + 16, vcc), vhalf + v_st(vr + 32, vcc), vhalf + v_st(vr + 48, vcc)};
+  const unsigned kofs = (unsigned)((sr * a.ldk + sc) * 2), vofs = (unsigned)((vr * a.ldk + vc) * 2);
+  const ATT_GAS char* Kc = (const ATT_GAS char*)a.K; const ATT_GAS char* Vc = (const ATT_GAS char*)a.V;
+  const long ldk16 = 16 * a.ldk * 2, ldk32 = 32 * a.ldk * 2, ldk64 = 64 * a.ldk * 2;
+  const int vb0 = (int)(uintptr_t)(lds + PU_V0) + role * 16384 + v_rd_base(lane);
+  const float qf = (float)(a.q0 + pr * QBLK + r32), nsl = a.nsl; const int kt0 = a.kt0, qw0 = a.q0 + pr * QBLK, NT = a.nt;
+  struct { bf16x8 k0, k1, v0, v1, v2, v3; } sg[2];
+#define PLOADK(i, t) do { const long tb_ = (long)(kt0 + (t)) * ldk64; sg[i].k0 = *reinterpret_cast<const ATT_GAS bf16x8*>(Kc + tb_ + kofs); sg[i].k1 = *reinterpret_cast<const ATT_GAS bf16x8*>(Kc + tb_ + ldk32 + kofs); } while (0)
+#define PLOADV(i, t) do { const long tb_ = (long)(kt0 + (t)) * ldk64; sg[i].v0 = *reinterpret_cast<const ATT_GAS bf16x8*>(Vc + tb_ + vofs); sg[i].v1 = *reinterpret_cast<const ATT_GAS bf16x8*>(Vc + tb_ + ldk16 + vofs); \
+    sg[i].v2 = *reinterpret_cast<const ATT_GAS bf16x8*>(Vc + tb_ + 2 * ldk16 + vofs); sg[i].v3 = *reinterpret_cast<const ATT_GAS bf16x8*>(Vc + tb_ + 3 * ldk16 + vofs); } while (0)
+#define PWRITEK(b, i) do { char* kb_ = lds + PU_K0 + (b) * 16384; *(bf16x8*)(kb_ + ksw0) = sg[i].k0; *(bf16x8*)(kb_ + ksw1) = sg[i].k1; } while (0)
+#define PWRITEV(b, i) do { char* vb_ = lds + PU_V0 + (b) * 32768; *(bf16x8*)(vb_ + vst[0]) = sg[i].v0; *(bf16x8*)(vb_ + vst[1]) = sg[i].v1; *(bf16x8*)(vb_ + vst[2]) = sg[i].v2; *(bf16x8*)(vb_ + vst[3]) = sg[i].v3; } while (0)
+#define PSTEP(t, TP) do {                                                                                                                        \
+    if ((t) + 2 < NT) PLOADK(TP, (t) + 2);                                                                                                        \
+    if ((t) + 1 < NT) PLOADV(TP, (t) + 1);                                                                                                        \
+    SBAR();                                                                                                                                       \
+    if ((t) >= 1) {                                                                                    \
+      const int sp_ = ((TP) ^ 1) * 4 + pr;                                                                                                        \
+      if (role == (TP)) {                              \
+        const char* ps_ = lds + PU_PS + sp_ * 4096 + lane * 16;                                                                                   \
+        pa0 = *(const bf16x8*)(ps_); pa1 = *(const bf16x8*)(ps_ + 1024); pa2 = *(const bf16x8*)(ps_ + 2048); pa3 = *(const bf16x8*)(ps_ + 3072);   \
+        l_part *= AL[sp_ * 32 + r32];                                                                                                             \
+      }                                                                                                                                           \
+      if (__builtin_amdgcn_readfirstlane(__float_as_int(FL[sp_])) != 0) {                                                                         \
+        _Pragma("unroll") for (int r = 0; r < 16; ++r) { const float al_ = AL[sp_ * 32 + crow(r, hi)];                                            \
+          _Pragma("unroll") for (int d = 0; d < 4; ++d) o[d][r] *= al_; } }                                                                       \
+      pv_pipe(o, vb0 + ((TP) ^ 1) * 32768, pa0, pa1, pa2, pa3);                                                                                     \
+    }                                                                                                                                             \
+    if (role == (TP) && (t) < NT) {                                                                      \
+      float m_reg = M_INIT; if ((t) >= 1) m_reg = MX[(((TP) ^ 1) * 4 + pr) * 32 + r32];                                                          \
+      f32x16 p0, p1; const int k0_ = (kt0 + (t)) * KVBLK; const float kf0_ = (float)(k0_ + 4 * hi);                                               \
+      const int side_ = (k0_ + KVBLK - 1 < qw0) ? 1 : ((k0_ > qw0 + QBLK - 1) ? -1 : 0);                                                          \
+      qkt<false>(p0, p1, (const bf16*)(lds + PU_K0 + (TP) * 16384), qr, r32, hi, qf - kf0_, kf0_, nsl, 0.f, 0.f, side_);                          \
+      float mn_, al_; partialSM(p0, p1, m_reg, mn_, al_);                                                                                         \
+      float l_new = l_part; finishSM(p0, p1, al_, l_new, pa0, pa1, pa2, pa3); l_part = l_new;                                                     \
+      const int sc_ = (TP) * 4 + pr; char* ps_ = lds + PU_PS + sc_ * 4096 + lane * 16;                                                            \
+      *(bf16x8*)(ps_) = pa0; *(bf16x8*)(ps_ + 1024) = pa1; *(bf16x8*)(ps_ + 2048) = pa2; *(bf16x8*)(ps_ + 3072) = pa3;                           \
+      if (hi == 0) { AL[sc_ * 32 + r32] = al_; MX[sc_ * 32 + r32] = mn_; }                                                                        \
+      const bool any_ = __any(al_ < 1.f); if (lane == 0) FL[sc_] = any_ ? 1.f : 0.f;                                                              \
+    }                                                                                                                                             \
+    SBAR();                                                                                                                                       \
+    if ((t) + 1 < NT) PWRITEK((TP) ^ 1, (TP) ^ 1);                                    \
+    if ((t) < NT) PWRITEV(TP, (TP) ^ 1);                                                                                                 \
+    asm volatile("s_waitcnt lgkmcnt(0)" ::: "memory"); __syncthreads();                                                                           \
+  } while (0)
+  PLOADK(0, 0); PWRITEK(0, 0);
+  if (1 < NT) PLOADK(1, 1);
+  PLOADV(1, 0);
+  asm volatile("s_waitcnt lgkmcnt(0)" ::: "memory"); __syncthreads();
+  for (int t = 0; t <= NT; t += 2) {
+    PSTEP(t, 0);
+    if (t + 1 <= NT) PSTEP(t + 1, 1);
+  }
+  if (hi == 0) LL[(pr * 2 + role) * 32 + r32] = l_part;
+  asm volatile("s_waitcnt lgkmcnt(0)" ::: "memory"); __syncthreads();
+  float rli[16];
+#pragma unroll
+  for (int r = 0; r < 16; ++r) rli[r] = __builtin_amdgcn_rcpf(LL[(pr * 2) * 32 + crow(r, hi)] + LL[(pr * 2 + 1) * 32 + crow(r, hi)]);
+  ATT_GAS float* Ow = a.O + (long)(pr * QBLK) * a.ldo + role * 128;
+#pragma unroll
+  for (int r = 0; r < 16; ++r) { const int orow = crow(r, hi);
+#pragma unroll
+    for (int d0 = 0; d0 < 4; ++d0) Ow[(long)orow * a.ldo + d0 * 32 + r32] = o[d0][r] * rli[r]; }
+  __syncthreads();
+#undef PLOADK
+#undef PLOADV
+#undef PWRITEK
+#undef PWRITEV
+#undef PSTEP
+}
+
+__device__ __forceinline__ void attn_split_unit(const PairArgs& a_in, char* lds, float* xs  ) {
+  PairArgs a = a_in;
+  asm volatile("" : "+s"(a.Q), "+s"(a.ldq), "+s"(a.K), "+s"(a.V), "+s"(a.ldk));
+  asm volatile("" : "+s"(a.q0), "+s"(a.kt0), "+s"(a.nt), "+s"(a.O), "+s"(a.ldo));
+  int tid_ = threadIdx.x; asm volatile("" : "+v"(tid_));
+  const int tid = tid_, wid = tid >> 6, lane = tid & 63, r32 = lane & 31, hi = lane >> 5;
+  const int pr = __builtin_amdgcn_readfirstlane(wid & 3), role = __builtin_amdgcn_readfirstlane(wid >> 2);
+  float* AL = xs; float* LL = xs + 256; float* FL = xs + 512;
+  const int t8 = tid & 255, sr = t8 >> 4, sc = (t8 & 15) * 8, vr = t8 >> 5, vc = (t8 & 31) * 8;
+  const int ksw0 = KSWZ(sr, sc * 2), ksw1 = KSWZ(sr + 16, sc * 2), ksw2 = KSWZ(sr + 32, sc * 2), ksw3 = KSWZ(sr + 48, sc * 2);
+  const int vhalf = (vc >> 7) * 16384, vcc = vc & 127;
+  const unsigned kofs = (unsigned)((sr * a.ldk + sc) * 2), vofs = (unsigned)((vr * a.ldk + vc) * 2);
+  const ATT_GAS char* Kc = (const ATT_GAS char*)a.K; const ATT_GAS char* Vc = (const ATT_GAS char*)a.V;
+  const long ldk8 = 8 * a.ldk * 2, ldk16 = 16 * a.ldk * 2, ldk64 = 64 * a.ldk * 2;
+  const int kt0 = a.kt0, NT = a.nt;
+#define PLOADK(t) do { const long tb_ = (long)(kt0 + (t)) * ldk64; sk0 = *reinterpret_cast<const ATT_GAS bf16x8*>(Kc + tb_ + kofs); sk1 = *reinterpret_cast<const ATT_GAS bf16x8*>(Kc + tb_ + ldk16 + kofs); \
+    sk2 = *reinterpret_cast<const ATT_GAS bf16x8*>(Kc + tb_ + 2 * ldk16 + kofs); sk3 = *reinterpret_cast<const ATT_GAS bf16x8*>(Kc + tb_ + 3 * ldk16 + kofs); } while (0)
+#define PLOADV(t) do { const ATT_GAS char* vp_ = Vc + (long)(kt0 + (t)) * ldk64 + vofs; sv0 = *reinterpret_cast<const ATT_GAS bf16x8*>(vp_); sv1 = *reinterpret_cast<const ATT_GAS bf16x8*>(vp_ + ldk8); \
+    sv2 = *reinterpret_cast<const ATT_GAS bf16x8*>(vp_ + 2 * ldk8); sv3 = *reinterpret_cast<const ATT_GAS bf16x8*>(vp_ + 3 * ldk8); sv4 = *reinterpret_cast<const ATT_GAS bf16x8*>(vp_ + 4 * ldk8); \
+    sv5 = *reinterpret_cast<const ATT_GAS bf16x8*>(vp_ + 5 * ldk8); sv6 = *reinterpret_cast<const ATT_GAS bf16x8*>(vp_ + 6 * ldk8); sv7 = *reinterpret_cast<const ATT_GAS bf16x8*>(vp_ + 7 * ldk8); } while (0)
+#define PWRITEK(b) do { char* kb_ = lds + PU_K0 + (b) * 16384; *(bf16x8*)(kb_ + ksw0) = sk0; *(bf16x8*)(kb_ + ksw1) = sk1; *(bf16x8*)(kb_ + ksw2) = sk2; *(bf16x8*)(kb_ + ksw3) = sk3; } while (0)
+#define PWRITEV(b) do { char* vb_ = lds + PU_V0 + (b) * 32768 + vhalf; *(bf16x8*)(vb_ + v_st(vr, vcc)) = sv0; *(bf16x8*)(vb_ + v_st(vr + 8, vcc)) = sv1; *(bf16x8*)(vb_ + v_st(vr + 16, vcc)) = sv2; \
+    *(bf16x8*)(vb_ + v_st(vr + 24, vcc)) = sv3; *(bf16x8*)(vb_ + v_st(vr + 32, vcc)) = sv4; *(bf16x8*)(vb_ + v_st(vr + 40, vcc)) = sv5; *(bf16x8*)(vb_ + v_st(vr + 48, vcc)) = sv6; \
+    *(bf16x8*)(vb_ + v_st(vr + 56, vcc)) = sv7; } while (0)
+#define SYNC_ONLY() do { asm volatile("s_waitcnt lgkmcnt(0)" ::: "memory"); __syncthreads(); } while (0)
+  if (role == 0) {
+    bf16x8 sk0, sk1, sk2, sk3;
+    PLOADK(0); PWRITEK(0);
+    SYNC_ONLY();
+    bf16x8 qr[8]; float m_reg = M_INIT, l_reg = 0.f;
+    const ATT_GAS bf16* Qw = a.Q + (long)(pr * QBLK + r32) * a.ldq + hi * 8;
+#pragma unroll
+    for (int d0 = 0; d0 < 8; ++d0) qr[d0] = *reinterpret_cast<const ATT_GAS bf16x8*>(Qw + d0 * 16);
+    asm volatile("" : "+v"(qr[0]), "+v"(qr[1]), "+v"(qr[2]), "+v"(qr[3]), "+v"(qr[4]), "+v"(qr[5]), "+v"(qr[6]), "+v"(qr[7]));
+    const float qf = (float)(a.q0 + pr * QBLK + r32), nsl = a.nsl; const int qw0 = a.q0 + pr * QBLK;
+    const int kb0 = (int)(uintptr_t)(lds + PU_K0) + r32 * 256;
+    int kx[8];
+#pragma unroll
+    for (int d0 = 0; d0 < 8; ++d0) kx[d0] = ((d0 * 16 + hi * 8) * 2) ^ ((r32 & 7) << 4);
+#define SSTEP(t, TP) do { if ((t) + 1 < NT) PLOADK((t) + 1); SBAR();                                                                                                      \
+      if ((t) < NT) {                                                                                                                             \
+        f32x16 p0, p1; const int k0_ = (kt0 + (t)) * KVBLK; const float kf0_ = (float)(k0_ + 4 * hi);                                             \
+        const int side_ = (k0_ + KVBLK - 1 < qw0) ? 1 : ((k0_ > qw0 + QBLK - 1) ? -1 : 0);                                                        \
+        __builtin_amdgcn_s_setprio(2); qkt_pipe(p0, p1, kb0 + (TP) * 16384, kx, qr, qf - kf0_, nsl, side_); __builtin_amdgcn_s_setprio(0);         \
+        float mn_, al_; bf16x8 pa0, pa1, pa2, pa3; partialSM(p0, p1, m_reg, mn_, al_); finishSM(p0, p1, al_, l_reg, pa0, pa1, pa2, pa3);          \
+        const int sc_ = (TP) * 4 + pr; char* ps_ = lds + PU_PS + sc_ * 4096 + lane * 16;                                                          \
+        *(bf16x8*)(ps_) = pa0; *(bf16x8*)(ps_ + 1024) = pa1; *(bf16x8*)(ps_ + 2048) = pa2; *(bf16x8*)(ps_ + 3072) = pa3;                         \
+        if (hi == 0) AL[sc_ * 32 + r32] = al_;                                                                                                    \
+        const bool any_ = __any(al_ < 1.f); if (lane == 0) FL[sc_] = any_ ? 1.f : 0.f;                                                            \
+      }                                                                                                                                           \
+      SBAR(); if ((t) + 1 < NT) PWRITEK((TP) ^ 1); SYNC_ONLY(); } while (0)
+    for (int t = 0; t <= NT; t += 2) { SSTEP(t, 0); if (t + 1 <= NT) SSTEP(t + 1, 1); }
+#undef SSTEP
+    if (hi == 0) LL[pr * 32 + r32] = l_reg;
+    asm volatile("s_waitcnt lgkmcnt(0)" ::: "memory"); __syncthreads();
+  } else {
+    f32x16 o[8] = {};
+    const int vb0 = (int)(uintptr_t)(lds + PU_V0) + v_rd_base(lane);
+    bf16x8 sv0, sv1, sv2, sv3, sv4, sv5, sv6, sv7;
+    SYNC_ONLY();
+#define VSTEP(t, TP) do { if ((t) < NT) PLOADV(t); SBAR();                                                                                        \
+      if ((t) >= 1) {                                                                                                                             \
+        const int sp_ = ((TP) ^ 1) * 4 + pr; const char* ps_ = lds + PU_PS + sp_ * 4096 + lane * 16;                                              \
+        const bf16x8 pa0 = *(const bf16x8*)(ps_), pa1 = *(const bf16x8*)(ps_ + 1024), pa2 = *(const bf16x8*)(ps_ + 2048), pa3 = *(const bf16x8*)(ps_ + 3072); \
+        if (__builtin_amdgcn_readfirstlane(__float_as_int(FL[sp_])) != 0) {                                                                       \
+          _Pragma("unroll") for (int r = 0; r < 16; ++r) { const float al_ = AL[sp_ * 32 + crow(r, hi)];                                          \
+            _Pragma("unroll") for (int d = 0; d < 8; ++d) o[d][r] *= al_; } }                                                                     \
+        pv_pipe(o, vb0 + ((TP) ^ 1) * 32768, pa0, pa1, pa2, pa3);                                                                                 \
+        pv_pipe(o + 4, vb0 + ((TP) ^ 1) * 32768 + 16384, pa0, pa1, pa2, pa3);                                                                     \
+      }                                                                                                                                           \
+      SBAR(); if ((t) < NT) PWRITEV(TP); SYNC_ONLY(); } while (0)
+    for (int t = 0; t <= NT; t += 2) { VSTEP(t, 0); if (t + 1 <= NT) VSTEP(t + 1, 1); }
+#undef VSTEP
+    asm volatile("s_waitcnt lgkmcnt(0)" ::: "memory"); __syncthreads();
+    float rli[16];
+#pragma unroll
+    for (int r = 0; r < 16; ++r) rli[r] = __builtin_amdgcn_rcpf(LL[pr * 32 + crow(r, hi)]);
+    ATT_GAS float* Ow = a.O + (long)(pr * QBLK) * a.ldo;
+#pragma unroll
+    for (int r = 0; r < 16; ++r) { const int orow = crow(r, hi);
+#pragma unroll
+      for (int d0 = 0; d0 < 8; ++d0) Ow[(long)orow * a.ldo + d0 * 32 + r32] = o[d0][r] * rli[r]; }
+  }
+  __syncthreads();
+#undef PLOADK
+#undef PLOADV
+#undef PWRITEK
+#undef PWRITEV
+#undef SYNC_ONLY
+}
 #undef KSWZ
 #undef SBAR
 }
@@ -503,7 +735,7 @@
 constexpr int RING_OFF = 0, RING_BYTES = 131072;
 constexpr int LDSCTL_OFF = RING_BYTES, MISC_OFF = LDSCTL_OFF + 320, BND_OFF = LDSCTL_OFF + 1024;
 constexpr int LDS_BYTES = 147456;
-static_assert(att::SHM_ATTN <= RING_BYTES, "attention LDS fits the ring region");
+static_assert(att::SHM_ATTN <= RING_BYTES && att::PU_LDS <= RING_BYTES, "attention LDS fits the ring region");
 
 #define GAS __attribute__((address_space(1)))
 #define LAS __attribute__((address_space(3)))
@@ -670,25 +902,39 @@
 __device__ __forceinline__ void rows_post(Frame& F, const bf16* Y, const float* xs, float* xd, const float* gate, const float* nga,
                                           const float* ngb, const float* scale, const float* shift, bf16* H, bool doH) {
     PHASE_IDS();
-    for (int m = gw; m < M; m += F.NGW) {
-        const int b = m / SEQ; f32x4 v[8]; float ss = 0.f;
-#pragma unroll
-        for (int j = 0; j < 8; ++j) { const v2u w = *(const v2u*)(Y + (size_t)m * DM + 4 * lane + 256 * j); v[j] = (f32x4){bf_lo(w.x), bf_hi(w.x), bf_lo(w.y), bf_hi(w.y)};
-            ss += (v[j].x * v[j].x + v[j].y * v[j].y) + (v[j].z * v[j].z + v[j].w * v[j].w); }
-        const float r = 1.f / sqrtf(wave_sum(ss) * (1.f / DM) + EPS); float ss2 = 0.f;
-#pragma unroll
-        for (int j = 0; j < 8; ++j) { const int c = 4 * lane + 256 * j;
-            const f32x4 xv = *(const f32x4*)(xs + (size_t)m * DM + c), g = *(const f32x4*)(gate + (size_t)b * MODW + c), na = *(const f32x4*)(nga + c);
-            v[j] = xv + g * ((v[j] * r) * na);
-            ss2 += (v[j].x * v[j].x + v[j].y * v[j].y) + (v[j].z * v[j].z + v[j].w * v[j].w);
-            *(f32x4*)(xd + (size_t)m * DM + c) = v[j]; }
+    for (int m0 = gw; m0 < M; m0 += 2 * F.NGW) {
+        const int m1 = m0 + F.NGW;
+        const bool two = m1 < M; const int mm[2] = {m0, two ? m1 : m0};
+        v2u yw[2][8]; f32x4 xv[2][8];
+#pragma unroll
+        for (int q = 0; q < 2; ++q)
+#pragma unroll
+            for (int j = 0; j < 8; ++j) { yw[q][j] = *(const v2u*)(Y + (size_t)mm[q] * DM + 4 * lane + 256 * j); xv[q][j] = *(const f32x4*)(xs + (size_t)mm[q] * DM + 4 * lane + 256 * j); }
+        f32x4 v[2][8]; float ss[2] = {0.f, 0.f};
+#pragma unroll
+        for (int q = 0; q < 2; ++q)
+#pragma unroll
+            for (int j = 0; j < 8; ++j) { v[q][j] = (f32x4){bf_lo(yw[q][j].x), bf_hi(yw[q][j].x), bf_lo(yw[q][j].y), bf_hi(yw[q][j].y)};
+                ss[q] += (v[q][j].x * v[q][j].x + v[q][j].y * v[q][j].y) + (v[q][j].z * v[q][j].z + v[q][j].w * v[q][j].w); }
+        float r[2], ss2[2] = {0.f, 0.f};
+#pragma unroll
+        for (int q = 0; q < 2; ++q) r[q] = 1.f / sqrtf(wave_sum(ss[q]) * (1.f / DM) + EPS);
+#pragma unroll
+        for (int q = 0; q < 2; ++q) { const int b = mm[q] / SEQ;
+#pragma unroll
+            for (int j = 0; j < 8; ++j) { const int c = 4 * lane + 256 * j;
+                const f32x4 g = *(const f32x4*)(gate + (size_t)b * MODW + c), na = *(const f32x4*)(nga + c);
+                v[q][j] = xv[q][j] + g * ((v[q][j] * r[q]) * na);
+                ss2[q] += (v[q][j].x * v[q][j].x + v[q][j].y * v[q][j].y) + (v[q][j].z * v[q][j].z + v[q][j].w * v[q][j].w);
+                if (q == 0 || two) *(f32x4*)(xd + (size_t)mm[q] * DM + c) = v[q][j]; } }
         if (doH) {
-            const float r2 = 1.f / sqrtf(wave_sum(ss2) * (1.f / DM) + EPS);
-#pragma unroll
-            for (int j = 0; j < 8; ++j) { const int c = 4 * lane + 256 * j;
-                const f32x4 g = *(const f32x4*)(ngb + c), sc = *(const f32x4*)(scale + (size_t)b * MODW + c), sh = *(const f32x4*)(shift + (size_t)b * MODW + c);
-                const f32x4 h = (v[j] * r2) * g * (sc + 1.f) + sh;
-                v2u o; o.x = pk2(h.x, h.y); o.y = pk2(h.z, h.w); *(v2u*)(H + (size_t)m * DM + c) = o; }
+#pragma unroll
+            for (int q = 0; q < 2; ++q) { const int b = mm[q] / SEQ; const float r2 = 1.f / sqrtf(wave_sum(ss2[q]) * (1.f / DM) + EPS);
+#pragma unroll
+                for (int j = 0; j < 8; ++j) { const int c = 4 * lane + 256 * j;
+                    const f32x4 g = *(const f32x4*)(ngb + c), sc = *(const f32x4*)(scale + (size_t)b * MODW + c), sh = *(const f32x4*)(shift + (size_t)b * MODW + c);
+                    const f32x4 h = (v[q][j] * r2) * g * (sc + 1.f) + sh;
+                    v2u o; o.x = pk2(h.x, h.y); o.y = pk2(h.z, h.w); if (q == 0 || two) *(v2u*)(H + (size_t)mm[q] * DM + c) = o; } }
         }
     }
 }
@@ -730,12 +976,12 @@
     const float t = 1.f - 2.f / (e + 1.f);
     return 0.5f * v * (1.f + t);
 }
-__device__ __forceinline__ void phase_actfix(Frame& F, const float* cw, const float* cb, bf16* ACT) {
+__device__ __forceinline__ void actfix_panel(Frame& F, int pm, const float* cw, const float* cb, bf16* ACT) {
     PHASE_IDS();
     const float* HG = (const float*)(F.ws + WS_HG); const float* HU = (const float*)(F.ws + WS_HU);
-    constexpr int NC4 = DFF / 4, NT = M / 256;
-    for (int it = (int)blockIdx.x * (NWAVES * 64) + tid; it < 2 * NT * NC4; it += F.G * NWAVES * 64) {
-        const int c = (it % NC4) * 4, rr = it / NC4, pm = rr >> 1, side = rr & 1;
+    constexpr int NC4 = DFF / 4;
+    for (int it = tid; it < 2 * NC4; it += NWAVES * 64) {
+        const int c = (it % NC4) * 4, side = it / NC4;
         const f32x4 z = {0.f, 0.f, 0.f, 0.f}; f32x4 gp, gc, gn, up; size_t row;
         if (side == 0) { gp = (pm % (SEQ / 256) == 0) ? z : *(const f32x4*)(HG + ((size_t)(pm - 1) * 4 + 3) * DFF + c); gc = *(const f32x4*)(HG + ((size_t)pm * 4 + 0) * DFF + c);
             gn = *(const f32x4*)(HG + ((size_t)pm * 4 + 1) * DFF + c); up = *(const f32x4*)(HU + ((size_t)pm * 2 + 0) * DFF + c); row = (size_t)pm * 256; }
@@ -747,6 +993,7 @@
         for (int i = 0; i < 4; ++i) r[i] = pg8::gelu_tanh_mul(fmaf(w0[i], gp[i], fmaf(w1[i], gc[i], fmaf(w2[i], gn[i], bb[i]))), up[i]);
         v2u o; o.x = pk2(r[0], r[1]); o.y = pk2(r[2], r[3]); *(v2u*)(ACT + row * DFF + c) = o;
     }
+    asm volatile("s_waitcnt vmcnt(0)" ::: "memory"); __syncthreads();
 }
 __device__ __forceinline__ float alibi16(int i) { return exp2f(-0.5f * (float)(i + 1)); }
 __device__ __forceinline__ void phase_attn_ab(Frame& F, int jl) {
@@ -809,24 +1056,21 @@
         const int i = __builtin_amdgcn_readfirstlane((int)*slot);
         __syncthreads();
         if (i >= 1024) break;
-        const int h = 7 - (i >> 7), qb = i & 15, vh = (i >> 4) & 1, j = (i >> 5) & 1, b = (i >> 6) & 1, q0 = qb * 256; const size_t row0 = (size_t)b * SEQ;
+        const int h = 7 - (i >> 7), qb = i & 31, j = (i >> 5) & 1, b = (i >> 6) & 1, q0 = qb * 128; const size_t row0 = (size_t)b * SEQ;
         const float slope = exp2f(-(float)(h + 1));
-        const float* QN = NRM + ((b * 8 + h) * 2 + j) * 64; const float* KN = QN + 2048;
-        const float* SS = QN + 4096;
-        const float qn = fmaxf(fmaxf(QN[4 * qb], QN[4 * qb + 1]), fmaxf(QN[4 * qb + 2], QN[4 * qb + 3]));
-        const float smin = fminf(fminf(SS[4 * qb], SS[4 * qb + 1]), fminf(SS[4 * qb + 2], SS[4 * qb + 3])) - 0.05f;
-        const int klo = 64 * lane, d1 = klo - (q0 + 255), d2 = q0 - (klo + 63), dmin = d1 > 0 ? d1 : (d2 > 0 ? d2 : 0);
+        const float* QN = NRM + ((b * 8 + h) * 2 + j) * 64; const float* KN = QN + 2048; const float* SS = QN + 4096;
+        const float qn = fmaxf(QN[2 * qb], QN[2 * qb + 1]);
+        const float smin = fminf(SS[2 * qb], SS[2 * qb + 1]) - 0.05f;
+        const int klo = 64 * lane, d1 = klo - (q0 + 127), d2 = q0 - (klo + 63), dmin = d1 > 0 ? d1 : (d2 > 0 ? d2 : 0);
         const float bound = att::SCALE * 1.02f * qn * KN[lane] - slope * (float)dmin;
         const unsigned long long need = __ballot((bound - smin > -25.f) || (dmin == 0));
-        int t_lo = (int)__builtin_ctzll(need), t_hi = 64 - (int)__builtin_clzll(need);
-        if ((t_hi - t_lo) & 1) { if (t_lo > 0) --t_lo; else ++t_hi; }
-        att::UnitArgs a;
+        const int t_lo = (int)__builtin_ctzll(need), t_hi = 64 - (int)__builtin_clzll(need);
+        att::PairArgs a;
         a.Q = (const GAS bf16*)P + (row0 + q0) * C_IN + h * 256 + j * 128; a.ldq = C_IN;
-        a.K = (const GAS bf16*)P + row0 * C_IN + 2048 + h * 256 + j * 128; a.V = (const GAS bf16*)P + row0 * C_IN + 4096 + h * 256 + vh * 128; a.ldk = C_IN;
-        a.q0 = q0; a.L = SEQ; a.kt0 = t_lo; a.nt = t_hi - t_lo;
-        a.nsl = -slope / att::SCALE; a.radius = 0.f; a.m_init = att::M_INIT; a.l_init = 0.f;
-        a.Of = (GAS float*)AT + ((size_t)j * M + row0 + q0) * DM + h * 256 + vh * 128; a.Ob = nullptr; a.ldo = DM; a.lse = nullptr; a.ldl = 0;
-        att::attn_unit<false, 2>(a, F.ldsg + RING_OFF);
+        a.K = (const GAS bf16*)P + row0 * C_IN + 2048 + h * 256 + j * 128; a.V = (const GAS bf16*)P + row0 * C_IN + 4096 + h * 256; a.ldk = C_IN;
+        a.q0 = q0; a.kt0 = t_lo; a.nt = t_hi - t_lo; a.nsl = -slope / att::SCALE;
+        a.O = (GAS float*)AT + ((size_t)j * M + row0 + q0) * DM + h * 256; a.ldo = DM;
+        att::attn_split_unit(a, F.ldsg + RING_OFF, (float*)(F.ldsg + BND_OFF));
     }
 }
 
@@ -883,14 +1127,15 @@
             if (even) { DUP(16) phase_attn_ab(F, jl); GB(); rows_bmerge(F, AT, (const float*)(F.ws + WS_LSE), O); }
             else { phase_cnorm(F); GB(); phase_attn_c(F, ctl + CW_QUEUE + 64 * jl); GB();
                 rows_subln(F, AT, AT + (size_t)M * DM, F.c_lambda + (size_t)jl * 4 * 128, F.c_subln_g + (size_t)jl * 256, 0.8f - 0.6f * __expf(-0.3f * (float)l), O); }
-        } else phase_actfix(F, F.conv_w + (size_t)l * 3 * DFF, F.conv_b + (size_t)l * DFF, ACT);
-        GB();
+            GB();
+        }
         {
             pg8::Gemm g; int K;
             if (sub == 0) { if (even) { K = AB_OUT; g.Bt = (const bf16*)(F.ws + WS_WABOUT) + (size_t)jl * DM * AB_OUT; } else { K = DM; g.Bt = (const bf16*)(F.ws + WS_WCOUT) + (size_t)jl * DM * DM; } g.A = O; }
             else { K = DFF; g.Bt = (const bf16*)(F.ws + WS_WDOWN) + (size_t)l * DM * DFF; g.A = ACT; }
             g.M = M; g.N = DM; g.K = K;
             pg8::StaticOrder S; S.init(M, DM, F.G, (int)blockIdx.x);
+            if (sub == 1) { pg8::Unit u0; if (S.next(0, u0)) actfix_panel(F, u0.pm, F.conv_w + (size_t)l * 3 * DFF, F.conv_b + (size_t)l * DFF, ACT); }
             pg8::EpiBf16<0> E{Y, DM, nullptr, 0, 0, 1.f};
             DUP(8) pg8::gemm_phase<pg8::EpiBf16<0>, pg8::StaticOrder, false, true>(F.lds + RING_OFF, g, S, E);
         }
```

Result: faster. 4.350 ms (-5.4%).
